# Kernel tuning notes

Measured on AMD Instinct MI355X. Metric: run time of the kernel, lower is better.

## Reference

```python
"""One inference step of a hybrid streaming encoder trunk (DEPTH layers, here 1).

Each layer: RMSNorm -> ONE combined input projection whose columns are split into two
parallel head groups (Hymba style):
  A) chunk-causal multi-scale retention (RetNet, chunkwise-recurrent form), 4 heads
  B) DSA sparse attention: a lightweight indexer picks top-k admissible keys per query,
     then GQA softmax attention over the GATHERED keys, partial rotary (1/4 dims, theta 5e5)
Each branch has its own SiLU gate path (Mamba-block style widening); gated outputs are
concatenated and mixed by ONE output projection; plain residual add; final RMSNorm.
Chunk-causal: frame t reads its own CHUNK=64 chunk and all earlier frames.

Inputs:
  x_prompt   (BATCH, SEQ, D_MODEL)          first SEQ frames of BATCH new streams, positions 0..SEQ-1
  x_sample   (DEC_BATCH, DEC_SEQ, D_MODEL)  next frames of DEC_BATCH running streams, positions PAST_LEN..
  state_ret  (DEPTH, DEC_BATCH, RET_HEADS, RET_HEAD_DIM, RET_HEAD_DIM)  retention state after position PAST_LEN-1
  cache_k    (DEPTH, DEC_BATCH, PAST_LEN, ATT_KV_HEADS, ATT_HEAD_DIM)  rotated attention keys
  cache_v    (DEPTH, DEC_BATCH, PAST_LEN, ATT_KV_HEADS, ATT_HEAD_DIM)  attention values
  cache_kidx (DEPTH, DEC_BATCH, PAST_LEN, IDX_DIM)                     rotated indexer keys
  norm_g (DEPTH, D_MODEL), w_in (DEPTH, D_MODEL, D_IN), ret_gn_g (DEPTH, RET_WIDTH),
  w_out (DEPTH, MIX_WIDTH, D_MODEL), final_g (D_MODEL)
Output tuple:
  (y_prompt        (BATCH, SEQ, D_MODEL),
   y_sample        (DEC_BATCH, DEC_SEQ, D_MODEL),
   state_ret_p     (DEPTH, BATCH, RET_HEADS, RET_HEAD_DIM, RET_HEAD_DIM),
   k_p             (DEPTH, BATCH, SEQ, ATT_KV_HEADS, ATT_HEAD_DIM),
   v_p             (DEPTH, BATCH, SEQ, ATT_KV_HEADS, ATT_HEAD_DIM),
   kidx_p          (DEPTH, BATCH, SEQ, IDX_DIM),
   state_ret_s     (DEPTH, DEC_BATCH, RET_HEADS, RET_HEAD_DIM, RET_HEAD_DIM),
   k_s             (DEPTH, DEC_BATCH, DEC_SEQ, ATT_KV_HEADS, ATT_HEAD_DIM),
   v_s             (DEPTH, DEC_BATCH, DEC_SEQ, ATT_KV_HEADS, ATT_HEAD_DIM),
   kidx_s          (DEPTH, DEC_BATCH, DEC_SEQ, IDX_DIM))
"""
import jax, jax.numpy as jnp
from jax import lax

D_MODEL = 1024
BATCH = 16
SEQ = 2048
DEPTH = 1
DEC_BATCH = 8
DEC_SEQ = 64
PAST_LEN = 2048

CHUNK = 64
QUERY_BLOCK = 128
MIX_WIDTH = D_MODEL
RET_HEADS = 4
RET_HEAD_DIM = MIX_WIDTH // 2 // RET_HEADS
RET_WIDTH = RET_HEADS * RET_HEAD_DIM
RET_ROPE_THETA = 10000.0
ATT_HEADS = 8
ATT_HEAD_DIM = (MIX_WIDTH - RET_WIDTH) // ATT_HEADS
ATT_WIDTH = ATT_HEADS * ATT_HEAD_DIM
ATT_KV_HEADS = 2
ATT_ROT_DIM = ATT_HEAD_DIM // 4
ATT_ROPE_THETA = 500000.0
IDX_HEADS = 8
IDX_DIM = 64
IDX_ROT_DIM = IDX_DIM // 4
MAX_TOPK = 256
NORM_EPS = 1e-6
SPLIT_SIZES = (RET_WIDTH, RET_WIDTH, RET_WIDTH, RET_WIDTH,
               ATT_WIDTH, ATT_KV_HEADS * ATT_HEAD_DIM, ATT_KV_HEADS * ATT_HEAD_DIM, ATT_WIDTH,
               IDX_HEADS * IDX_DIM, IDX_DIM, IDX_HEADS)
D_IN = sum(SPLIT_SIZES)
SPLIT_POINTS = tuple(sum(SPLIT_SIZES[:i + 1]) for i in range(len(SPLIT_SIZES) - 1))


def rmsnorm(x, g):
    xf = x.astype(jnp.float32)
    r = lax.rsqrt(jnp.mean(xf * xf, axis=-1, keepdims=True) + NORM_EPS)
    return (xf * r).astype(x.dtype) * g


def rope(x, pos, rot_dim, theta):
    half = rot_dim // 2
    inv = jnp.power(theta, -jnp.arange(half, dtype=jnp.float32) / half)
    ang = pos.astype(jnp.float32)[:, None] * inv[None, :]
    cos = jnp.cos(ang)[None, :, None, :].astype(x.dtype)
    sin = jnp.sin(ang)[None, :, None, :].astype(x.dtype)
    x1 = x[..., :half]
    x2 = x[..., half:rot_dim]
    return jnp.concatenate([x1 * cos - x2 * sin, x2 * cos + x1 * sin, x[..., rot_dim:]], axis=-1)


def retention(q, k, v, s0):
    """Chunk-causal multi-scale retention: o_n = sum_{m visible} gamma^|n-m| (q_n.k_m) v_m.
    q, k: (B, T, H, dk); v: (B, T, H, dv); s0: (B, H, dk, dv) state after the previous chunk."""
    b, t, h, dk = q.shape
    dv = v.shape[-1]
    c = min(t, CHUNK)
    nc = t // c
    log_gamma = jnp.log1p(-jnp.exp2(-5.0 - jnp.arange(h, dtype=jnp.float32)))
    n = jnp.arange(c, dtype=jnp.float32)
    intra = jnp.exp(log_gamma[:, None, None] * jnp.abs(n[:, None] - n[None, :])).astype(q.dtype)
    to_end = jnp.exp(log_gamma[None, :] * (c - 1.0 - n)[:, None]).astype(q.dtype)
    from_start = jnp.exp(log_gamma[None, :] * (n + 1.0)[:, None]).astype(q.dtype)
    chunk_decay = jnp.exp(log_gamma * c)
    qc = q.reshape(b, nc, c, h, dk)
    kc = k.reshape(b, nc, c, h, dk)
    vc = v.reshape(b, nc, c, h, dv)
    scores = jnp.einsum('bcnhd,bcmhd->bchnm', qc, kc) * intra
    out = jnp.einsum('bchnm,bcmhe->bcnhe', scores, vc)
    kv = jnp.einsum('bcmhd,bcmhe->cbhde', kc * to_end[:, :, None], vc).astype(jnp.float32)

    def step(s, kv_c):
        return s * chunk_decay[None, :, None, None] + kv_c, s

    s_final, s_prev = lax.scan(step, s0.astype(jnp.float32), kv)
    out = out + jnp.einsum('bcnhd,cbhde->bcnhe', qc * from_start[:, :, None], s_prev.astype(q.dtype))
    return out.reshape(b, t, h, dv), s_final.astype(q.dtype)


def dsa_attend(q, qi, wi, qpos, k, v, ki, kpos, topk):
    """Indexer top-k selection then GQA softmax attention over the gathered keys.
    q (B,Q,H,hd), qi (B,Q,HI,di), wi (B,Q,HI), k/v (B,L,KVH,hd), ki (B,L,di)."""
    b, nq, _, hd = q.shape
    logits = jax.nn.relu(jnp.einsum('bqhd,bld->bqhl', qi, ki))
    index = jnp.einsum('bqhl,bqh->bql', logits, wi).astype(jnp.float32)
    admissible = (kpos // CHUNK)[None, :] <= (qpos // CHUNK)[:, None]
    index = jnp.where(admissible[None], index, -jnp.inf)
    top_val, sel = lax.top_k(index, topk)
    valid = jnp.isfinite(top_val)
    gather = jax.vmap(lambda rows, idx: rows[idx])
    kg = gather(k, sel)
    vg = gather(v, sel)
    qg = q.reshape(b, nq, ATT_KV_HEADS, ATT_HEADS // ATT_KV_HEADS, hd)
    s = jnp.einsum('bqkgd,bqnkd->bqkgn', qg, kg).astype(jnp.float32) * (hd ** -0.5)
    s = jnp.where(valid[:, :, None, None, :], s, -jnp.inf)
    p = jax.nn.softmax(s, axis=-1).astype(v.dtype)
    o = jnp.einsum('bqkgn,bqnkd->bqkgd', p, vg)
    return o.reshape(b, nq, ATT_WIDTH)


def mixer_layer(x, pos, ret_state, past_k, past_v, past_ki, norm_g, w_in, ret_gn_g, w_out):
    b, t, _ = x.shape
    h = rmsnorm(x, norm_g)
    proj = jnp.einsum('btd,de->bte', h, w_in)
    rq, rk, rv, rg, aq, ak, av, ag, iq, ik, iw = jnp.split(proj, SPLIT_POINTS, axis=-1)

    rq = rope(rq.reshape(b, t, RET_HEADS, RET_HEAD_DIM), pos, RET_HEAD_DIM, RET_ROPE_THETA)
    rk = rope(rk.reshape(b, t, RET_HEADS, RET_HEAD_DIM), pos, RET_HEAD_DIM, RET_ROPE_THETA) * (RET_HEAD_DIM ** -0.5)
    rv = rv.reshape(b, t, RET_HEADS, RET_HEAD_DIM)
    ro, new_ret = retention(rq, rk, rv, ret_state)
    ro = rmsnorm(ro, ret_gn_g.reshape(RET_HEADS, RET_HEAD_DIM)).reshape(b, t, RET_WIDTH) * jax.nn.silu(rg)

    aq = rope(aq.reshape(b, t, ATT_HEADS, ATT_HEAD_DIM), pos, ATT_ROT_DIM, ATT_ROPE_THETA)
    ak = rope(ak.reshape(b, t, ATT_KV_HEADS, ATT_HEAD_DIM), pos, ATT_ROT_DIM, ATT_ROPE_THETA)
    av = av.reshape(b, t, ATT_KV_HEADS, ATT_HEAD_DIM)
    iq = rope(iq.reshape(b, t, IDX_HEADS, IDX_DIM), pos, IDX_ROT_DIM, ATT_ROPE_THETA)
    ik = rope(ik.reshape(b, t, 1, IDX_DIM), pos, IDX_ROT_DIM, ATT_ROPE_THETA)[:, :, 0]
    iw = iw * (IDX_HEADS ** -0.5 * IDX_DIM ** -0.5)

    if past_k is None:
        n_keys = t
        topk = min(MAX_TOPK, n_keys // 4)
        nb = t // QUERY_BLOCK

        def blocks(a):
            return a.reshape((b, nb, QUERY_BLOCK) + a.shape[2:]).swapaxes(0, 1)

        def attend_block(args):
            qb, qib, wib, posb = args
            return dsa_attend(qb, qib, wib, posb, ak, av, ik, pos, topk)

        ao = lax.map(attend_block, (blocks(aq), blocks(iq), blocks(iw), pos.reshape(nb, QUERY_BLOCK)))
        ao = ao.swapaxes(0, 1).reshape(b, t, ATT_WIDTH)
    else:
        n_keys = past_k.shape[1] + t
        topk = min(MAX_TOPK, n_keys // 4)
        k_all = jnp.concatenate([past_k, ak], axis=1)
        v_all = jnp.concatenate([past_v, av], axis=1)
        ki_all = jnp.concatenate([past_ki, ik], axis=1)
        kpos = jnp.arange(n_keys, dtype=jnp.int32)
        ao = dsa_attend(aq, iq, iw, pos, k_all, v_all, ki_all, kpos, topk)
    ao = ao * jax.nn.silu(ag)

    mix = jnp.einsum('bte,ed->btd', jnp.concatenate([ro, ao], axis=-1), w_out)
    return x + mix, new_ret, ak, av, ik


def setup_inputs(seed: int = 0) -> dict:
    key = jax.random.key(seed)
    ks = jax.random.split(key, 11)
    f32 = jnp.float32
    return {
        'x_prompt': jax.random.normal(ks[0], (BATCH, SEQ, D_MODEL), f32),
        'x_sample': jax.random.normal(ks[1], (DEC_BATCH, DEC_SEQ, D_MODEL), f32),
        'state_ret': 0.05 * jax.random.normal(ks[2], (DEPTH, DEC_BATCH, RET_HEADS, RET_HEAD_DIM, RET_HEAD_DIM), f32),
        'cache_k': jax.random.normal(ks[3], (DEPTH, DEC_BATCH, PAST_LEN, ATT_KV_HEADS, ATT_HEAD_DIM), f32),
        'cache_v': jax.random.normal(ks[4], (DEPTH, DEC_BATCH, PAST_LEN, ATT_KV_HEADS, ATT_HEAD_DIM), f32),
        'cache_kidx': jax.random.normal(ks[5], (DEPTH, DEC_BATCH, PAST_LEN, IDX_DIM), f32),
        'norm_g': 1.0 + 0.05 * jax.random.normal(ks[6], (DEPTH, D_MODEL), f32),
        'w_in': jax.random.normal(ks[7], (DEPTH, D_MODEL, D_IN), f32) * (D_MODEL ** -0.5),
        'ret_gn_g': 1.0 + 0.05 * jax.random.normal(ks[8], (DEPTH, RET_WIDTH), f32),
        'w_out': jax.random.normal(ks[9], (DEPTH, MIX_WIDTH, D_MODEL), f32) * (MIX_WIDTH ** -0.5),
        'final_g': 1.0 + 0.05 * jax.random.normal(ks[10], (D_MODEL,), f32),
    }


def reference(x_prompt, x_sample, state_ret, cache_k, cache_v, cache_kidx, norm_g, w_in, ret_gn_g, w_out, final_g):
    pos_p = jnp.arange(x_prompt.shape[1], dtype=jnp.int32)
    pos_s = PAST_LEN + jnp.arange(x_sample.shape[1], dtype=jnp.int32)
    xp = x_prompt
    xs = x_sample
    ret_p, k_p, v_p, ki_p = [], [], [], []
    ret_s, k_s, v_s, ki_s = [], [], [], []
    for l in range(DEPTH):
        zero_state = jnp.zeros((xp.shape[0], RET_HEADS, RET_HEAD_DIM, RET_HEAD_DIM), xp.dtype)
        xp, sp, kp, vp, ip = mixer_layer(xp, pos_p, zero_state, None, None, None,
                                         norm_g[l], w_in[l], ret_gn_g[l], w_out[l])
        xs, ss, kss, vss, iss = mixer_layer(xs, pos_s, state_ret[l], cache_k[l], cache_v[l], cache_kidx[l],
                                            norm_g[l], w_in[l], ret_gn_g[l], w_out[l])
        ret_p.append(sp); k_p.append(kp); v_p.append(vp); ki_p.append(ip)
        ret_s.append(ss); k_s.append(kss); v_s.append(vss); ki_s.append(iss)
    y_prompt = rmsnorm(xp, final_g)
    y_sample = rmsnorm(xs, final_g)
    return (y_prompt, y_sample,
            jnp.stack(ret_p), jnp.stack(k_p), jnp.stack(v_p), jnp.stack(ki_p),
            jnp.stack(ret_s), jnp.stack(k_s), jnp.stack(v_s), jnp.stack(ki_s))
```

## Files before the change

### kernel.hip

```cpp
#include <hip/hip_runtime.h>
#include <hip/hip_cooperative_groups.h>
#include <stdint.h>
#include <cstdio>
namespace cg = cooperative_groups;

typedef __attribute__((ext_vector_type(8))) short bf16x8;
typedef __attribute__((ext_vector_type(4))) short s16x4;
typedef __attribute__((ext_vector_type(16))) float f32x16;
typedef __attribute__((ext_vector_type(4))) float f32x4;
typedef unsigned short u16;
typedef unsigned long long u64;


#define DI __device__ __forceinline__
#define MFMA32(a, b, c) __builtin_amdgcn_mfma_f32_32x32x16_bf16((a), (b), (c), 0, 0, 0)
#define MFMA16(a, b, c) __builtin_amdgcn_mfma_f32_16x16x32_bf16((a), (b), (c), 0, 0, 0)

#define NTOK 33280
#define NPROMPT 32768
#define LDS_BYTES 163840
#define HALF_LDS 81920
#define LAS __attribute__((address_space(3)))
#define KPITCH 2116

struct Params {
  const float *x_p, *x_s, *state_ret, *cache_k, *cache_v, *cache_kidx, *norm_g, *w_in, *ret_gn_g, *w_out, *final_g;
  float* out;
  unsigned char* ws;
  DI u16* xb() const { return (u16*)(ws + 0ull); }
  DI float* kvT() const { return (float*)(ws + 0ull); }
  DI u16* WtIn() const { return (u16*)(ws + 136314880ull); }
  DI u16* WtOut() const { return (u16*)(ws + 144703488ull); }
  DI u16* qr() const { return (u16*)(ws + 146800640ull); }
  DI u16* kr() const { return (u16*)(ws + 180879360ull); }
  DI u16* sprevT() const { return (u16*)(ws + 214958080ull); }
  DI u16* qi() const { return (u16*)(ws + 214958080ull); }
  DI u16* krT() const { return (u16*)(ws + 249036800ull); }
  DI u16* vrT() const { return (u16*)(ws + 283115520ull); }
  DI u16* gate() const { return (u16*)(ws + 317194240ull); }
  DI u16* mix() const { return (u16*)(ws + 385351680ull); }
  DI u16* qa() const { return (u16*)(ws + 453509120ull); }
  DI u16* kaP() const { return (u16*)(ws + 487587840ull); }
  DI u16* kaS() const { return (u16*)(ws + 495976448ull); }
  DI u16* vaTP() const { return (u16*)(ws + 500301824ull); }
  DI u16* vaTS() const { return (u16*)(ws + 508690432ull); }
  DI u16* kiP() const { return (u16*)(ws + 513015808ull); }
  DI u16* kiS() const { return (u16*)(ws + 517210112ull); }
  DI float* rinv() const { return (float*)(ws + 519372800ull); }
  DI float* wi() const { return (float*)(ws + 519505920ull); }
  DI float* cosR() const { return (float*)(ws + 520570880ull); }
  DI float* sinR() const { return (float*)(ws + 521111552ull); }
  DI float* cosA() const { return (float*)(ws + 521652224ull); }
  DI float* sinA() const { return (float*)(ws + 521719808ull); }
  DI unsigned* bar() const { return (unsigned*)(ws + 530573312ull); }
  DI u64* maskbits() const { return (u64*)(ws + 521787392ull); }
};

#define OUT_Y 0
#define OUT_STP (34078720)
#define OUT_KP (OUT_STP + 1048576)
#define OUT_VP (OUT_KP + 4194304)
#define OUT_KIP (OUT_VP + 4194304)
#define OUT_STS (OUT_KIP + 2097152)
#define OUT_KS (OUT_STS + 524288)
#define OUT_VS (OUT_KS + 65536)
#define OUT_KIS (OUT_VS + 65536)

typedef __bf16 bf16x2_t __attribute__((ext_vector_type(2)));
typedef float f32x2_t __attribute__((ext_vector_type(2)));
typedef unsigned u32x4_t __attribute__((ext_vector_type(4)));
typedef unsigned u32x2_t __attribute__((ext_vector_type(2)));
DI unsigned pk2(float a, float b) { f32x2_t v = {a, b}; bf16x2_t r = __builtin_convertvector(v, bf16x2_t); return __builtin_bit_cast(unsigned, r); }
DI u16 f2bf(float x) { return (u16)(pk2(x, x) & 0xffffu); }
DI bf16x8 ldg8(const u16* p) { return *(const bf16x8*)p; }
DI s16x4 ldg4(const u16* p) { return *(const s16x4*)p; }
DI float siluf(float x) { return x / (1.f + __expf(-x)); }
DI int crow(int reg, int hh) { return (reg & 3) + 8 * (reg >> 2) + 4 * hh; }
DI const float* xrow(const Params& p, int g) { return g < NPROMPT ? p.x_p + (size_t)g * 1024 : p.x_s + (size_t)(g - NPROMPT) * 1024; }
DI float log2gamma(int h) { return log1pf(-exp2f(-5.f - (float)h)) * 1.4426950408889634f; }
DI bf16x8 pack8(float a0, float a1, float a2, float a3, float a4, float a5, float a6, float a7) {
  u32x4_t v = {pk2(a0, a1), pk2(a2, a3), pk2(a4, a5), pk2(a6, a7)};
  return __builtin_bit_cast(bf16x8, v);
}
DI s16x4 pack4(f32x4 v) { u32x2_t o = {pk2(v[0], v[1]), pk2(v[2], v[3])}; return __builtin_bit_cast(s16x4, o); }
DI int wave_sum(int v) {
  v += __builtin_amdgcn_update_dpp(0, v, 0xB1, 0xf, 0xf, false);
  v += __builtin_amdgcn_update_dpp(0, v, 0x4E, 0xf, 0xf, false);
  v += __builtin_amdgcn_update_dpp(0, v, 0x124, 0xf, 0xf, false);
  v += __builtin_amdgcn_update_dpp(0, v, 0x128, 0xf, 0xf, false);
  return __builtin_amdgcn_readlane(v, 0) + __builtin_amdgcn_readlane(v, 16) + __builtin_amdgcn_readlane(v, 32) + __builtin_amdgcn_readlane(v, 48);
}
DI f32x16 zero16() { f32x16 z; for (int i = 0; i < 16; ++i) z[i] = 0.f; return z; }

#define XB_TMO      128
#define XB_XCNT(j)  (256  + 64 * (j))
#define XB_XSUB(j)  (1280 + 64 * (j))
#define XB_XGEN(j)  (2304 + 64 * (j))
#define XB_TOP      3328
#define XB_TOPGEN   3392
#define XB_WG(i)    (3456 + 64 * (i))
#define XCD_BAR_WORDS (3456 + 64 * 256)
#define XB_SPIN_CAP (1u << 18)
DI unsigned xb_ld(unsigned* p) { return __hip_atomic_load(p, __ATOMIC_RELAXED, __HIP_MEMORY_SCOPE_AGENT); }
DI unsigned xb_add(unsigned* p, unsigned v) { return __hip_atomic_fetch_add(p, v, __ATOMIC_RELAXED, __HIP_MEMORY_SCOPE_AGENT); }
DI unsigned xb_xcc_id() { return (unsigned)__builtin_amdgcn_s_getreg((3 << 11) | 20) & 0xFu; }
#define XB_SPIN(cond, bar) do { unsigned _sp = 0; while (cond) { __builtin_amdgcn_s_sleep(1); \
    if ((++_sp & 255u) == 0u) { if (xb_ld(&(bar)[XB_TMO])) break; if (_sp > XB_SPIN_CAP) { atomicAdd(&(bar)[XB_TMO], 1u); break; } } } } while (0)
DI void xcd_barrier_complete(unsigned* bar, unsigned x, unsigned& nloc, unsigned& nx) {
  const unsigned G = gridDim.x * gridDim.y * gridDim.z;
  unsigned sum, cnt, mine, sp = 0u;
  for (;;) {
    sum = 0u; cnt = 0u; mine = 0u;
#pragma unroll
    for (unsigned j = 0; j < 16; ++j) { const unsigned c = xb_ld(&bar[XB_XCNT(j)]); sum += c; cnt += (c > 0u) ? 1u : 0u; mine = (j == x) ? c : mine; }
    if (sum == G) break;
    __builtin_amdgcn_s_sleep(1);
    if ((++sp & 255u) == 0u) { if (xb_ld(&bar[XB_TMO])) break; if (sp > XB_SPIN_CAP) { atomicAdd(&bar[XB_TMO], 1u); break; } }
  }
  nloc = mine > 0u ? mine : 1u; nx = cnt > 0u ? cnt : 1u;
}
DI void xcd_barrier(unsigned* bar) {
  asm volatile("s_waitcnt vmcnt(0)" ::: "memory");
  __syncthreads();
  if (threadIdx.x == 0) {
    __builtin_amdgcn_s_waitcnt(0);
    const unsigned x = xb_xcc_id();
    unsigned* slot = &bar[XB_WG(blockIdx.x)];
    unsigned nloc = xb_ld(slot), nx = xb_ld(slot + 1);
    if (nloc == 0u) { xcd_barrier_complete(bar, x, nloc, nx); __hip_atomic_store(slot, nloc, __ATOMIC_RELAXED, __HIP_MEMORY_SCOPE_AGENT); __hip_atomic_store(slot + 1, nx, __ATOMIC_RELAXED, __HIP_MEMORY_SCOPE_AGENT); }
    const unsigned old = xb_add(&bar[XB_XSUB(x)], 1u);
    const unsigned gen = old / nloc;
    if (old + 1u == (gen + 1u) * nloc) {
      __builtin_amdgcn_fence(__ATOMIC_RELEASE, "agent");
      asm volatile("s_waitcnt vmcnt(0)" ::: "memory");
      const unsigned og = xb_add(&bar[XB_TOP], 1u);
      const unsigned tg = og / nx;
      if (og + 1u == (tg + 1u) * nx) xb_add(&bar[XB_TOPGEN], 1u);
      else XB_SPIN(xb_ld(&bar[XB_TOPGEN]) == tg, bar);
      __builtin_amdgcn_fence(__ATOMIC_ACQUIRE, "agent");
      xb_add(&bar[XB_XGEN(x)], 1u);
      asm volatile("s_waitcnt vmcnt(0)" ::: "memory");
    } else {
      XB_SPIN(xb_ld(&bar[XB_XGEN(x)]) == gen, bar);
      __builtin_amdgcn_fence(__ATOMIC_ACQUIRE, "agent");
      asm volatile("s_waitcnt vmcnt(0)" ::: "memory");
    }
  }
  __syncthreads();
}

DI void phase_prep(const Params& p, int tid) {
  const int gt = blockIdx.x * 512 + tid, GT = gridDim.x * 512;
  const int lane = tid & 63;
  for (int row0 = (gt >> 6) * 2; row0 < NTOK; row0 += (GT >> 6) * 2) {
    f32x4 v[2][4];
#pragma unroll
    for (int rr = 0; rr < 2; ++rr) {
      const float* sp = xrow(p, row0 + rr);
#pragma unroll
      for (int i = 0; i < 4; ++i) v[rr][i] = *(const f32x4*)(sp + i * 256 + lane * 4);
    }
#pragma unroll
    for (int rr = 0; rr < 2; ++rr) {
      float ss = 0.f;
#pragma unroll
      for (int i = 0; i < 4; ++i) ss += v[rr][i][0] * v[rr][i][0] + v[rr][i][1] * v[rr][i][1] + v[rr][i][2] * v[rr][i][2] + v[rr][i][3] * v[rr][i][3];
#pragma unroll
      for (int o = 32; o >= 1; o >>= 1) ss += __shfl_xor(ss, o);
#pragma unroll
      for (int i = 0; i < 4; ++i) *(s16x4*)(p.xb() + (size_t)(row0 + rr) * 1024 + i * 256 + lane * 4) = pack4(v[rr][i]);
      if (lane == 0) p.rinv()[row0 + rr] = rsqrtf(ss * (1.f / 1024.f) + 1e-6f);
    }
  }
  for (int i = gt; i < 4096 * 128; i += GT) {
    int n = i & 4095, kg = i >> 12;
    int sc = n;
    if (n < 1024) { const int P = n & 127; sc = (n & ~127) + 64 * ((P >> 4) & 1) + 16 * (P >> 5) + (P & 15); }
    float a[8];
#pragma unroll
    for (int j = 0; j < 8; ++j) a[j] = (n < 3912) ? p.w_in[(size_t)(kg * 8 + j) * 3912 + sc] * p.norm_g[kg * 8 + j] : 0.f;
    *(bf16x8*)(p.WtIn() + (size_t)n * 1024 + kg * 8) = pack8(a[0], a[1], a[2], a[3], a[4], a[5], a[6], a[7]);
  }
  for (int i = gt; i < 1024 * 128; i += GT) {
    int n = i % 1024, kg = i / 1024;
    float a[8];
#pragma unroll
    for (int j = 0; j < 8; ++j) a[j] = p.w_out[(size_t)(kg * 8 + j) * 1024 + n];
    *(bf16x8*)(p.WtOut() + (size_t)n * 1024 + kg * 8) = pack8(a[0], a[1], a[2], a[3], a[4], a[5], a[6], a[7]);
  }
  for (int i = gt; i < 2112 * 64; i += GT) {
    int pos = i >> 6, k = i & 63;
    float inv = powf(10000.f, -(float)k / 64.f);
    float ang = (float)pos * inv;
    p.cosR()[i] = cosf(ang); p.sinR()[i] = sinf(ang);
  }
  for (int i = gt; i < 2112 * 8; i += GT) {
    int pos = i >> 3, k = i & 7;
    float inv = powf(500000.f, -(float)k / 8.f);
    float ang = (float)pos * inv;
    p.cosA()[i] = cosf(ang); p.sinA()[i] = sinf(ang);
  }
  for (int i = gt; i < 8 * 2048 * 2 * 8; i += GT) {
    int dg = i & 7, kvh = (i >> 3) & 1, t = (i >> 4) & 2047, b = i >> 15;
    const float* s = p.cache_k + ((size_t)(b * 2048 + t) * 2 + kvh) * 64 + dg * 8;
    *(bf16x8*)(p.kaS() + ((size_t)(b * 2 + kvh) * 2112 + t) * 64 + dg * 8) = pack8(s[0], s[1], s[2], s[3], s[4], s[5], s[6], s[7]);
  }
  for (int i = gt; i < 8 * 2 * 256 * 64; i += GT) {
    int d = i & 63, tg = (i >> 6) & 255, kvh = (i >> 14) & 1, b = i >> 15;
    float a[8];
#pragma unroll
    for (int j = 0; j < 8; ++j) a[j] = p.cache_v[((size_t)(b * 2048 + tg * 8 + j) * 2 + kvh) * 64 + d];
    *(bf16x8*)(p.vaTS() + ((size_t)(b * 2 + kvh) * 64 + d) * 2112 + tg * 8) = pack8(a[0], a[1], a[2], a[3], a[4], a[5], a[6], a[7]);
  }
  for (int i = gt; i < 8 * 2048 * 8; i += GT) {
    int dg = i & 7, t = (i >> 3) & 2047, b = i >> 14;
    const float* s = p.cache_kidx + (size_t)(b * 2048 + t) * 64 + dg * 8;
    *(bf16x8*)(p.kiS() + ((size_t)b * 2112 + t) * 64 + dg * 8) = pack8(s[0], s[1], s[2], s[3], s[4], s[5], s[6], s[7]);
  }
}

namespace pg8 {
constexpr int BM = 256, BK = 64, HALF = 128, HTB = HALF * BK * 2, STAGE_BYTES = 8 * HTB, NXCD = 8, WGM = 8;
DI int lds_byte(int r, int c) { const int st = (r >> 4) * 2 + (c >> 5), rr = r & 15, cc = c & 31, ob = rr * 64 + cc * 2; return st * 1024 + (ob ^ (((ob >> 9) & 1) << 5)); }
DI void stage_rc(int b, int& R, int& C) { const int st = b / 1024, sb = b % 1024, swz = sb ^ (((sb >> 9) & 1) << 5); R = (st >> 1) * 16 + swz / 64; C = (st & 1) * 32 + (swz % 64) / 2; }
struct Unit { int pm, pn; };
struct Gemm { const u16* A; const u16* Bt; int M, N, K; };
struct StaticOrder {
  int nM, nN, nwg, G, c; unsigned long long permtab;
  DI void init(int M, int N, int G_, int c_) { nM = M / BM; nN = N / BM; nwg = nM * nN; G = G_; c = c_; permtab = 0xFEDCBA9876543210ull; }
  DI bool next(int i, Unit& u) const {
    const long L = (long)i * G + c; if (L >= nwg) return false;
    int wgid = (int)L; { const int q = nwg / NXCD, r = nwg % NXCD, xcd = wgid % NXCD, off = wgid / NXCD; wgid = (xcd < r ? xcd * (q + 1) : r * (q + 1) + (xcd - r) * q) + off; }
    const int nig = WGM * nN, gid = wgid / nig, fm = gid * WGM, gsz = (nM - fm) < WGM ? (nM - fm) : WGM;
    u.pm = fm + ((wgid % nig) % gsz); u.pn = (int)((permtab >> (4 * ((wgid % nig) / gsz))) & 15ull); return true;
  }
};
template <class Epi>
DI void gemm_phase(LAS unsigned char* lds, const Gemm g, const StaticOrder& S, const Epi& E) {
  int tid = threadIdx.x; asm volatile("" : "+v"(tid));
  const int wid = __builtin_amdgcn_readfirstlane(tid >> 6), lane = tid & 63, wr = wid >> 2, wc = wid & 3, fr = lane & 15, fq = lane >> 4;
  const int K = g.K, nt = K / BK;
  unsigned voffA[2], voffB[2];
#pragma unroll
  for (int i = 0; i < 2; ++i) { int R, C; stage_rc(tid * 16 + i * 8192, R, C); voffA[i] = (unsigned)(R * K + C) * 2u; voffB[i] = voffA[i]; }
  const size_t kstep = (size_t)(BK * 2);
  const size_t hstep = (size_t)HALF * K * 2;
  const size_t tstep = 2 * hstep;
  const unsigned ldsw = (unsigned)wid * 1024u;
  const int aoff = lds_byte(wr * 64 + fr, fq * 8), boff = lds_byte(wc * 32 + fr, fq * 8);
#define PG8_SA(b, h) (((b) * 2 + (h)) * HTB)
#define PG8_SB(b, h) ((4 + (b) * 2 + (h)) * HTB)
#define PG8_STAGE(bufoff, gbase, voff) do { _Pragma("unroll") for (int _i = 0; _i < 2; ++_i) \
    __builtin_amdgcn_global_load_lds((const unsigned*)((const char*)(gbase) + (voff)[_i]), (LAS unsigned*)(lds + (bufoff) + ldsw + _i * 8192), 16, 0, 0); } while (0)
#define PG8_LDA(dst, b, h) do { _Pragma("unroll") for (int m = 0; m < 4; ++m) _Pragma("unroll") for (int k = 0; k < 2; ++k) dst[m][k] = *(const LAS bf16x8*)(lds + PG8_SA(b, h) + aoff + m * 2048 + k * 1024); } while (0)
#define PG8_LDB(dst, b, h) do { _Pragma("unroll") for (int n = 0; n < 2; ++n) _Pragma("unroll") for (int k = 0; k < 2; ++k) dst[n][k] = *(const LAS bf16x8*)(lds + PG8_SB(b, h) + boff + n * 2048 + k * 1024); } while (0)
#define PG8_MMA(ai, bj, At, Bt) do { __builtin_amdgcn_s_setprio(1); _Pragma("unroll") for (int m = 0; m < 4; ++m) _Pragma("unroll") for (int n = 0; n < 2; ++n) _Pragma("unroll") for (int k = 0; k < 2; ++k) \
    acc[ai][bj][m][n] = __builtin_amdgcn_mfma_f32_16x16x32_bf16(Bt[n][k], At[m][k], acc[ai][bj][m][n], 0, 0, 0); __builtin_amdgcn_s_setprio(0); } while (0)
#define PG8_WAIT_V(n) asm volatile("s_waitcnt vmcnt(" #n ")" ::: "memory")
#define PG8_WAIT_L(n) asm volatile("s_waitcnt lgkmcnt(" #n ")" ::: "memory")
#define PG8_BAR __builtin_amdgcn_s_barrier()
#define PG8_SCHED __builtin_amdgcn_sched_barrier(0)
  Unit cur, nxt; int ui = 0;
  if (!S.next(0, cur)) return;
  f32x4 acc[2][2][4][2];
#pragma unroll
  for (int a = 0; a < 2; ++a)
#pragma unroll
    for (int b = 0; b < 2; ++b)
#pragma unroll
      for (int m = 0; m < 4; ++m)
#pragma unroll
        for (int n = 0; n < 2; ++n) acc[a][b][m][n] = (f32x4){0.f, 0.f, 0.f, 0.f};
  bf16x8 At[4][2], B0[2][2], B1[2][2];
  const char* cA = (const char*)g.A + (size_t)cur.pm * tstep; const char* cB = (const char*)g.Bt + (size_t)cur.pn * tstep;
  PG8_STAGE(PG8_SB(0, 0), cB, voffB); PG8_STAGE(PG8_SA(0, 0), cA, voffA); PG8_STAGE(PG8_SB(0, 1), cB + hstep, voffB); PG8_STAGE(PG8_SA(0, 1), cA + hstep, voffA);
  if (wr == 1) PG8_BAR;
  PG8_WAIT_V(4); PG8_BAR;
  PG8_STAGE(PG8_SB(1, 0), cB + kstep, voffB); PG8_STAGE(PG8_SA(1, 0), cA + kstep, voffA); PG8_STAGE(PG8_SB(1, 1), cB + hstep + kstep, voffB);
  PG8_WAIT_V(6); PG8_BAR;
  for (;;) {
    const bool has_next = S.next(ui + 1, nxt);
    const char* nA = has_next ? (const char*)g.A + (size_t)nxt.pm * tstep : cA; const char* nB = has_next ? (const char*)g.Bt + (size_t)nxt.pn * tstep : cB;
#ifndef REPK
#define REPK 1
#endif
    for (int rk = 0; rk < REPK; ++rk) {
    const char* nA2 = (rk == REPK - 1) ? nA : cA; const char* nB2 = (rk == REPK - 1) ? nB : cB;
    for (int t = 0; t < nt; t += 2) {
      const bool last = (t == nt - 2);
      const char* a1 = cA + (size_t)(t + 1) * kstep;
      const char* a2 = last ? nA2 : cA + (size_t)(t + 2) * kstep; const char* b2 = last ? nB2 : cB + (size_t)(t + 2) * kstep;
      const char* a3 = a2 + kstep; const char* b3 = b2 + kstep;
      PG8_LDB(B0, 0, 0); PG8_SCHED; PG8_LDA(At, 0, 0); PG8_STAGE(PG8_SA(1, 1), a1 + hstep, voffA);
      PG8_WAIT_L(8); PG8_BAR; PG8_WAIT_L(0); PG8_MMA(0, 0, At, B0); PG8_BAR; PG8_SCHED;
      PG8_LDB(B1, 0, 1); PG8_STAGE(PG8_SB(0, 0), b2, voffB);
      PG8_BAR; PG8_WAIT_L(0); PG8_MMA(0, 1, At, B1); PG8_BAR;
      PG8_LDA(At, 0, 1); PG8_STAGE(PG8_SA(0, 0), a2, voffA);
      PG8_BAR; PG8_WAIT_L(0); PG8_MMA(1, 0, At, B0); PG8_BAR; PG8_SCHED;
      PG8_STAGE(PG8_SB(0, 1), b2 + hstep, voffB);
      PG8_WAIT_V(6); PG8_BAR; PG8_MMA(1, 1, At, B1); PG8_BAR;
      PG8_LDB(B0, 1, 0); PG8_SCHED; PG8_LDA(At, 1, 0); PG8_STAGE(PG8_SA(0, 1), a2 + hstep, voffA);
      PG8_WAIT_L(8); PG8_BAR; PG8_WAIT_L(0); PG8_MMA(0, 0, At, B0); PG8_BAR; PG8_SCHED;
      PG8_LDB(B1, 1, 1); PG8_STAGE(PG8_SB(1, 0), b3, voffB);
      PG8_BAR; PG8_WAIT_L(0); PG8_MMA(0, 1, At, B1); PG8_BAR;
      PG8_LDA(At, 1, 1); PG8_STAGE(PG8_SA(1, 0), a3, voffA);
      PG8_BAR; PG8_WAIT_L(0); PG8_MMA(1, 0, At, B0); PG8_BAR; PG8_SCHED;
      PG8_STAGE(PG8_SB(1, 1), b3 + hstep, voffB);
      PG8_WAIT_V(6); PG8_BAR; PG8_MMA(1, 1, At, B1); PG8_BAR;
    }
    }
    {
      Unit eu = cur; int ewr = wr, ewc = wc, efr = fr, efq = fq;
      asm volatile("" : "+s"(eu.pm), "+s"(eu.pn), "+s"(ewr), "+s"(ewc), "+v"(efr), "+v"(efq));
#ifndef REPEPI
#define REPEPI 1
#endif
      for (int re = 0; re < REPEPI; ++re) E(acc, eu, ewr, ewc, efr, efq, re);
    }
    if (!has_next) break;
#pragma unroll
    for (int a = 0; a < 2; ++a)
#pragma unroll
      for (int b = 0; b < 2; ++b)
#pragma unroll
        for (int m = 0; m < 4; ++m)
#pragma unroll
          for (int n = 0; n < 2; ++n) acc[a][b][m][n] = (f32x4){0.f, 0.f, 0.f, 0.f};
    cur = nxt; cA = nA; cB = nB; ++ui;
  }
  PG8_WAIT_V(0);
  if (wr == 0) PG8_BAR;
  PG8_BAR;
#undef PG8_SA
#undef PG8_SB
#undef PG8_STAGE
#undef PG8_LDA
#undef PG8_LDB
#undef PG8_MMA
#undef PG8_WAIT_V
#undef PG8_WAIT_L
#undef PG8_BAR
#undef PG8_SCHED
}
}


struct Epi1 {
  Params p; u16* tl;
  DI void flush_T(int lane, u16* dstbase, size_t fstride, const int* fmap_kind, int wc) const {}
  DI void operator()(f32x4 (&acc)[2][2][4][2], const pg8::Unit& u, int wr, int wc, int fr, int fq, int re) const {
#pragma unroll
    for (int ai = 0; ai < 2; ++ai)
#pragma unroll
      for (int m = 0; m < 4; ++m) {
        const float rv = re ? 1.f : (1.f / REPK) * p.rinv()[u.pm * 256 + ai * 128 + wr * 64 + 16 * m + fr];
#pragma unroll
        for (int bj = 0; bj < 2; ++bj)
#pragma unroll
          for (int n = 0; n < 2; ++n) acc[ai][bj][m][n] *= rv;
      }
    asm volatile("" ::: "memory");
    const bool samp = (u.pm * 256 >= NPROMPT);
#pragma unroll
    for (int bj = 0; bj < 2; ++bj) {
      const int blk = u.pn * 2 + bj;
      if (blk == 31) continue;
#pragma unroll
      for (int ai = 0; ai < 2; ++ai) {
        asm volatile("" : "+v"(fr), "+v"(fq));
        const int lane = fr + 16 * fq;
        const int P0 = 32 * wc + 4 * fq;
        const int R0 = u.pm * 256 + ai * 128 + wr * 64;
        int b, tb;
        if (!samp) { b = R0 >> 11; tb = R0 & 2047; } else { b = (R0 - NPROMPT) >> 6; tb = 0; }
        const int posb = samp ? 2048 : tb;
        const int T = samp ? 64 : 2048;
        if (blk < 8) {
          const int head = blk & 3;
          const int f0 = 16 * wc + 4 * fq;
          const float l2g = log2gamma(head);
#pragma unroll
          for (int m = 0; m < 4; ++m) {
            __builtin_amdgcn_sched_barrier(0);
            const int rr = 16 * m + fr, g = R0 + rr, pos = posb + rr;
            const f32x4 v0 = acc[ai][bj][m][0], v1 = acc[ai][bj][m][1];
            const f32x4 cs = *(const f32x4*)(p.cosR() + pos * 64 + f0), sn = *(const f32x4*)(p.sinR() + pos * 64 + f0);
            f32x4 o0 = v0 * cs - v1 * sn, o1 = v1 * cs + v0 * sn;
            if (blk < 4) {
              *(s16x4*)(p.qr() + (unsigned)g * 512 + head * 128 + f0) = pack4(o0);
              *(s16x4*)(p.qr() + (unsigned)g * 512 + head * 128 + 64 + f0) = pack4(o1);
            } else {
              o0 *= 0.08838834764831845f; o1 *= 0.08838834764831845f;
              *(s16x4*)(p.kr() + (unsigned)g * 512 + head * 128 + f0) = pack4(o0);
              *(s16x4*)(p.kr() + (unsigned)g * 512 + head * 128 + 64 + f0) = pack4(o1);
              const float dec = exp2f((float)(63 - (rr & 63)) * l2g);
#pragma unroll
              for (int j = 0; j < 4; ++j) {
                tl[(4 * fq + j) * 64 + rr] = f2bf(o0[j] * dec);
                tl[(16 + 4 * fq + j) * 64 + rr] = f2bf(o1[j] * dec);
              }
            }
          }
          if (blk >= 4) {
#pragma unroll
            for (int i = 0; i < 4; ++i) {
              const int id = lane + 64 * i, cp = id >> 3, tg = id & 7;
              const bf16x8 v = *(const bf16x8*)(tl + cp * 64 + tg * 8);
              const int f = 64 * (cp >> 4) + 16 * wc + (cp & 15);
              u16* dst = samp ? p.krT() + (unsigned)64 * 128 * 2048 + ((unsigned)(b * 4 + head) * 128 + f) * 64 + tg * 8
                              : p.krT() + ((unsigned)(b * 4 + head) * 128 + f) * 2048 + tb + tg * 8;
              *(bf16x8*)dst = v;
            }
          }
        } else if (blk < 12 || blk == 21) {
#pragma unroll
          for (int m = 0; m < 4; ++m) {
            __builtin_amdgcn_sched_barrier(0);
            const int rr = 16 * m + fr, g = R0 + rr;
#pragma unroll
            for (int n = 0; n < 2; ++n) {
              const f32x4 v = acc[ai][bj][m][n];
              if (blk == 21) {
                float* o = samp ? p.out + OUT_VS + (unsigned)(g - NPROMPT) * 128 + P0 + 16 * n : p.out + OUT_VP + (unsigned)g * 128 + P0 + 16 * n;
                *(f32x4*)o = v;
              }
#pragma unroll
              for (int j = 0; j < 4; ++j) tl[(16 * n + 4 * fq + j) * 64 + rr] = f2bf(v[j]);
            }
          }
#pragma unroll
          for (int i = 0; i < 4; ++i) {
            const int id = lane + 64 * i, cp = id >> 3, tg = id & 7;
            const bf16x8 v = *(const bf16x8*)(tl + cp * 64 + tg * 8);
            const int f = 32 * wc + cp;
            u16* dst;
            if (blk < 12) {
              const int head = blk & 3;
              dst = samp ? p.vrT() + (unsigned)64 * 128 * 2048 + ((unsigned)(b * 4 + head) * 128 + f) * 64 + tg * 8
                         : p.vrT() + ((unsigned)(b * 4 + head) * 128 + f) * 2048 + tb + tg * 8;
            } else {
              const int kvh = f >> 6, d = f & 63;
              dst = samp ? p.vaTS() + ((unsigned)(b * 2 + kvh) * 64 + d) * 2112 + 2048 + tg * 8
                         : p.vaTP() + ((unsigned)(b * 2 + kvh) * 64 + d) * 2048 + tb + tg * 8;
            }
            *(bf16x8*)dst = v;
          }
        } else if ((blk >= 12 && blk < 16) || (blk >= 22 && blk < 26)) {
          const int colbase = (blk < 16) ? (blk - 12) * 128 : 512 + (blk - 22) * 128;
#pragma unroll
          for (int m = 0; m < 4; ++m) {
            __builtin_amdgcn_sched_barrier(0);
            const int g = R0 + 16 * m + fr;
#pragma unroll
            for (int n = 0; n < 2; ++n) {
              f32x4 v = acc[ai][bj][m][n];
              v[0] = siluf(v[0]); v[1] = siluf(v[1]); v[2] = siluf(v[2]); v[3] = siluf(v[3]);
              *(s16x4*)(p.gate() + (unsigned)g * 1024 + colbase + P0 + 16 * n) = pack4(v);
            }
          }
        } else {
          const bool ropew = ((wc & 1) == 0) && !(blk == 30 && wc >= 2);
#pragma unroll
          for (int m = 0; m < 4; ++m) {
            __builtin_amdgcn_sched_barrier(0);
            const int rr = 16 * m + fr, g = R0 + rr, pos = posb + rr;
            f32x4 v0 = acc[ai][bj][m][0];
            const f32x4 v1 = acc[ai][bj][m][1];
            if (ropew) {
              f32x4 pr;
              pr[0] = __shfl_xor(v0[0], 32); pr[1] = __shfl_xor(v0[1], 32); pr[2] = __shfl_xor(v0[2], 32); pr[3] = __shfl_xor(v0[3], 32);
              const f32x4 cs = *(const f32x4*)(p.cosA() + pos * 8 + 4 * (fq & 1)), sn = *(const f32x4*)(p.sinA() + pos * 8 + 4 * (fq & 1));
              v0 = (fq < 2) ? v0 * cs - pr * sn : v0 * cs + pr * sn;
            }
            if (blk < 20) {
              const float sc = 0.125f * 1.4426950408889634f;
              *(s16x4*)(p.qa() + (unsigned)g * 512 + (blk - 16) * 128 + P0) = pack4(v0 * sc);
              *(s16x4*)(p.qa() + (unsigned)g * 512 + (blk - 16) * 128 + P0 + 16) = pack4(v1 * sc);
            } else if (blk == 20) {
              float* o = samp ? p.out + OUT_KS + (unsigned)(g - NPROMPT) * 128 + P0 : p.out + OUT_KP + (unsigned)g * 128 + P0;
              *(f32x4*)o = v0; *(f32x4*)(o + 16) = v1;
              const int kvh = wc >> 1, d = P0 & 63;
              u16* dst = samp ? p.kaS() + ((unsigned)(b * 2 + kvh) * 2112 + 2048 + rr) * 64 + d
                              : p.kaP() + ((unsigned)(b * 2 + kvh) * 2048 + tb + rr) * 64 + d;
              *(s16x4*)dst = pack4(v0); *(s16x4*)(dst + 16) = pack4(v1);
            } else if (blk < 30) {
              *(s16x4*)(p.qi() + (unsigned)g * 512 + (blk - 26) * 128 + P0) = pack4(v0);
              *(s16x4*)(p.qi() + (unsigned)g * 512 + (blk - 26) * 128 + P0 + 16) = pack4(v1);
            } else {
              if (wc < 2) {
                float* o = samp ? p.out + OUT_KIS + (unsigned)(g - NPROMPT) * 64 + P0 : p.out + OUT_KIP + (unsigned)g * 64 + P0;
                *(f32x4*)o = v0; *(f32x4*)(o + 16) = v1;
                u16* dst = samp ? p.kiS() + ((unsigned)b * 2112 + 2048 + rr) * 64 + P0 : p.kiP() + ((unsigned)b * 2048 + tb + rr) * 64 + P0;
                *(s16x4*)dst = pack4(v0); *(s16x4*)(dst + 16) = pack4(v1);
              } else if (wc == 2 && fq < 2) {
                *(f32x4*)(p.wi() + (unsigned)g * 8 + 4 * fq) = v0 * 0.044194173824159216f;
              }
            }
          }
        }
      }
    }
  }
};

DI unsigned hx_w(int row, int c8) { return (unsigned)(row * 256 + ((c8 ^ ((row & 15) << 1)) << 3)); }
DI unsigned hx_r(int row, int c16) { return (unsigned)(row * 256 + ((c16 ^ (row & 15)) << 4)); }
#define EPI_BAR() asm volatile("s_waitcnt lgkmcnt(0)\n\ts_barrier" ::: "memory")

struct Epi2 {
  Params p; unsigned char* hl;
  DI void operator()(f32x4 (&acc)[2][2][4][2], const pg8::Unit& u, int wr, int wc, int fr, int fq, int re) const {
    u16* z = p.gate();
    const int lane = fr + 16 * fq;
#pragma unroll
    for (int ai = 0; ai < 2; ++ai)
#pragma unroll
      for (int bj = 0; bj < 2; ++bj) {
#pragma unroll
        for (int m = 0; m < 4; ++m)
#pragma unroll
          for (int n = 0; n < 2; ++n)
            *(s16x4*)(hl + hx_w(16 * m + fr, 8 * wc + 4 * n + fq)) = pack4(acc[ai][bj][m][n] * (1.f / REPK));
        EPI_BAR();
        const unsigned R0 = u.pm * 256 + ai * 128 + wr * 64;
        const unsigned cb = u.pn * 256 + bj * 128;
#pragma unroll
        for (int i = 0; i < 4; ++i) {
          const int row = 16 * wc + 4 * i + (lane >> 4), c16 = lane & 15;
          const bf16x8 v = *(const bf16x8*)(hl + hx_r(row, c16));
          *(bf16x8*)(z + (R0 + row) * 1024u + cb + c16 * 8) = v;
        }
        EPI_BAR();
      }
  }
};

DI void ret_kv_item(const Params& p, int item, int tid) {
  const int lane = tid & 63, w = tid >> 6, r = lane & 31, hh = lane >> 5;
  const u16 *kT, *vT; int T, c;
  if (item < 2048) { const int bh = item >> 5; c = item & 31; T = 2048; kT = p.krT() + (size_t)bh * 128 * 2048; vT = p.vrT() + (size_t)bh * 128 * 2048; }
  else { const int bh = item - 2048; c = 0; T = 64; kT = p.krT() + (size_t)64 * 128 * 2048 + (size_t)bh * 128 * 64; vT = p.vrT() + (size_t)64 * 128 * 2048 + (size_t)bh * 128 * 64; }
  const int e0 = (w & 1) * 64, d0 = (w >> 1) * 64;
  f32x16 acc[2][2];
  acc[0][0] = zero16(); acc[0][1] = zero16(); acc[1][0] = zero16(); acc[1][1] = zero16();
#pragma unroll
  for (int ks = 0; ks < 4; ++ks) {
    bf16x8 a0 = ldg8(vT + (size_t)(e0 + r) * T + c * 64 + ks * 16 + hh * 8);
    bf16x8 a1 = ldg8(vT + (size_t)(e0 + 32 + r) * T + c * 64 + ks * 16 + hh * 8);
    bf16x8 b0 = ldg8(kT + (size_t)(d0 + r) * T + c * 64 + ks * 16 + hh * 8);
    bf16x8 b1 = ldg8(kT + (size_t)(d0 + 32 + r) * T + c * 64 + ks * 16 + hh * 8);
    acc[0][0] = MFMA32(a0, b0, acc[0][0]);
    acc[0][1] = MFMA32(a0, b1, acc[0][1]);
    acc[1][0] = MFMA32(a1, b0, acc[1][0]);
    acc[1][1] = MFMA32(a1, b1, acc[1][1]);
  }
  float* o = p.kvT() + (size_t)item * 16384;
#pragma unroll
  for (int a = 0; a < 2; ++a)
#pragma unroll
    for (int b = 0; b < 2; ++b)
#pragma unroll
      for (int i = 0; i < 16; ++i)
        o[(e0 + a * 32 + crow(i, hh)) * 128 + d0 + b * 32 + r] = acc[a][b][i];
}

template <int NS>
DI void select_query(const u16* krow, int nj, int lane, u64* dst) {
  unsigned key[NS];
#pragma unroll
  for (int j = 0; j < NS; ++j) { const unsigned k = krow[j * 64 + lane]; key[j] = (j < nj) ? k : 0u; }
  constexpr int NP = (NS + 1) / 2;
  unsigned pk[NP];
#pragma unroll
  for (int i = 0; i < NP; ++i) pk[i] = key[2 * i] | ((2 * i + 1 < NS ? key[2 * i + 1] : 0u) << 16);
  unsigned prefix = 0;
  int cntp = 0;
  const unsigned ones = 0x00010001u;
  for (int bit = 15; bit >= 0; --bit) {
    const unsigned cand = prefix | (1u << bit);
    const unsigned c1 = cand - 1u;
    const unsigned cv = c1 | (c1 << 16);
    unsigned acc0 = 0, acc1 = 0;
#pragma unroll
    for (int i = 0; i < NP; ++i) {
      unsigned d, m;
      asm("v_pk_sub_u16 %0, %1, %2 clamp" : "=v"(d) : "v"(pk[i]), "v"(cv));
      asm("v_pk_min_u16 %0, %1, %2" : "=v"(m) : "v"(d), "v"(ones));
      if (i & 1) acc1 += m; else acc0 += m;
    }
    const unsigned a = acc0 + acc1;
    const int cnt = wave_sum((int)((a & 0xffffu) + (a >> 16)));
    if (cnt >= 256) { prefix = cand; cntp = cnt; }
    if (cnt == 256) break;
  }
  int wlo = 0, whi = 0;
  if (cntp == 256) {
#pragma unroll
    for (int j = 0; j < NS; ++j) {
      const u64 sm = __ballot(key[j] >= prefix);
      if (lane == j) { wlo = (int)(unsigned)sm; whi = (int)(unsigned)(sm >> 32); }
    }
  } else {
    int cgt = 0;
#pragma unroll
    for (int j = 0; j < NS; ++j) cgt += (key[j] > prefix) ? 1 : 0;
    cgt = wave_sum(cgt);
    const int rneed = 256 - cgt;
    int running = 0;
    const u64 lt = (1ull << lane) - 1ull;
#pragma unroll
    for (int j = 0; j < NS; ++j) {
      const bool eq = key[j] == prefix;
      const u64 em = __ballot(eq);
      const int rank = running + __popcll(em & lt);
      const bool sel = (key[j] > prefix) || (eq && rank < rneed);
      const u64 sm = __ballot(sel);
      if (lane == j) { wlo = (int)(unsigned)sm; whi = (int)(unsigned)(sm >> 32); }
      running += __popcll(em);
    }
  }
  if (lane < nj) dst[lane] = ((u64)(unsigned)whi << 32) | (u64)(unsigned)wlo;
}

DI void idx_item(const Params& p, unsigned char* lds, int tid, bool samp, int b, int grp) {
  const int lane = tid & 63, w = tid >> 6;
  const int t0 = grp * 16;
  int L, g0; const u16* ki;
  if (!samp) { const int c = t0 >> 6; L = (c + 1) * 64; g0 = b * 2048 + t0; ki = p.kiP() + (size_t)b * 2048 * 64; }
  else { L = 2112; g0 = NPROMPT + b * 64 + t0; ki = p.kiS() + (size_t)b * 2112 * 64; }
  const int nj = L >> 6;
  if (L <= 256) {
    for (int qq = 0; qq < 4; ++qq) {
      const int q = w * 4 + qq;
      if (lane < nj) p.maskbits()[(size_t)(g0 + q) * 33 + lane] = ~0ull;
    }
    return;
  }
  u16* keys = (u16*)lds;
#ifndef REPMF
#define REPMF 1
#endif
#ifndef REPSEL
#define REPSEL 1
#endif
#ifndef REPKV
#define REPKV 1
#endif
  for (int rmf = 0; rmf < REPMF; ++rmf) {
    const int qn = lane & 15, quad = lane >> 4;
    bf16x8 qf[8][2];
    float wv[8];
#pragma unroll
    for (int h = 0; h < 8; ++h) {
      qf[h][0] = ldg8(p.qi() + (size_t)(g0 + qn) * 512 + h * 64 + quad * 8);
      qf[h][1] = ldg8(p.qi() + (size_t)(g0 + qn) * 512 + h * 64 + 32 + quad * 8);
      wv[h] = p.wi()[(size_t)(g0 + qn) * 8 + h];
    }
    bf16x8 A0[4], A1[4], N0[4], N1[4];
#pragma unroll
    for (int i = 0; i < 4; ++i) {
      const int kt = w + 4 * i;
      A0[i] = ldg8(ki + (size_t)(kt * 16 + qn) * 64 + quad * 8);
      A1[i] = ldg8(ki + (size_t)(kt * 16 + qn) * 64 + 32 + quad * 8);
    }
    for (int base = 0; base < nj; base += 4) {
#pragma unroll
      for (int i = 0; i < 4; ++i) {
        const int t = base + 4 + i;
        if (t < nj) {
          const int kt = w + 4 * t;
          N0[i] = ldg8(ki + (size_t)(kt * 16 + qn) * 64 + quad * 8);
          N1[i] = ldg8(ki + (size_t)(kt * 16 + qn) * 64 + 32 + quad * 8);
        }
      }
#pragma unroll
      for (int i = 0; i < 4; ++i) {
        const int t = base + i;
        if (t < nj) {
          const int kt = w + 4 * t;
          float idx[4] = {0.f, 0.f, 0.f, 0.f};
#pragma unroll
          for (int h = 0; h < 8; ++h) {
            f32x4 acc = {0.f, 0.f, 0.f, 0.f};
            acc = MFMA16(A0[i], qf[h][0], acc);
            acc = MFMA16(A1[i], qf[h][1], acc);
#pragma unroll
            for (int e = 0; e < 4; ++e) idx[e] += fmaxf(acc[e], 0.f) * wv[h];
          }
          s16x4 kv;
#pragma unroll
          for (int e = 0; e < 4; ++e) {
            _Float16 hv = (_Float16)idx[e];
            u16 bits = __builtin_bit_cast(u16, hv);
            kv[e] = (short)((bits & 0x8000) ? (u16)~bits : (u16)(bits | 0x8000));
          }
          *(s16x4*)(keys + qn * KPITCH + kt * 16 + quad * 4) = kv;
        }
      }
#pragma unroll
      for (int i = 0; i < 4; ++i) { A0[i] = N0[i]; A1[i] = N1[i]; }
    }
  }
  __syncthreads();
  for (int qq = 0; qq < 4 * REPSEL; ++qq) {
    const int q = w * 4 + (qq & 3);
    const u16* krow = keys + q * KPITCH;
    u64* dst = p.maskbits() + (size_t)(g0 + q) * 33;
    if (nj <= 8) select_query<8>(krow, nj, lane, dst);
    else if (nj <= 16) select_query<16>(krow, nj, lane, dst);
    else if (nj <= 24) select_query<24>(krow, nj, lane, dst);
    else select_query<33>(krow, nj, lane, dst);
  }
  __syncthreads();
}

DI void scan_item(const Params& p, int item, int tid) {
  if (item < 1024) {
    const int bh = item >> 4, slab = item & 15;
    const int idx = slab * 1024 + tid * 4;
    const int h = bh & 3;
    const float cd = exp2f(64.f * log2gamma(h));
    f32x4 s = {0.f, 0.f, 0.f, 0.f};
    for (int c = 0; c < 32; ++c) {
      const size_t base = (size_t)(bh * 32 + c) * 16384 + idx;
      s16x4 o = pack4(s);
      *(s16x4*)(p.sprevT() + base) = o;
      f32x4 kv = *(const f32x4*)(p.kvT() + base);
      s = s * cd + kv;
    }
    const int e = idx >> 7, d = idx & 127;
    float* o = p.out + OUT_STP + (size_t)bh * 16384;
#pragma unroll
    for (int j = 0; j < 4; ++j) o[(d + j) * 128 + e] = s[j];
  } else {
    const int it = item - 1024;
    const int bh = it >> 4, slab = it & 15;
    const int idx = slab * 1024 + tid * 4;
    const int h = bh & 3;
    const float cd = exp2f(64.f * log2gamma(h));
    const int e = idx >> 7, d = idx & 127;
    const float* s0 = p.state_ret + (size_t)bh * 16384;
    f32x4 s;
#pragma unroll
    for (int j = 0; j < 4; ++j) s[j] = s0[(d + j) * 128 + e];
    const size_t base = (size_t)(2048 + bh) * 16384 + idx;
    s16x4 o = pack4(s);
    *(s16x4*)(p.sprevT() + base) = o;
    f32x4 kv = *(const f32x4*)(p.kvT() + base);
    s = s * cd + kv;
    float* oo = p.out + OUT_STS + (size_t)bh * 16384;
#pragma unroll
    for (int j = 0; j < 4; ++j) oo[(d + j) * 128 + e] = s[j];
  }
}

DI void attn_item(const Params& p, unsigned char* lds, int tid, bool samp, int b, int c, int kvh, int qh) {
  const int lane = tid & 63, w = tid >> 6, r = lane & 31, hh = lane >> 5;
  const int T = samp ? 2112 : 2048;
  const int nkt = samp ? 33 : c + 1;
  const int g0 = (samp ? NPROMPT + b * 64 : b * 2048 + c * 64) + qh * 32;
  const u16* K = samp ? p.kaS() + (size_t)(b * 2 + kvh) * 2112 * 64 : p.kaP() + (size_t)(b * 2 + kvh) * 2048 * 64;
  const u16* VT = samp ? p.vaTS() + (size_t)(b * 2 + kvh) * 64 * 2112 : p.vaTP() + (size_t)(b * 2 + kvh) * 64 * 2048;
  const int head = kvh * 4 + w;
  u16* Ks = (u16*)lds;
  u16* Vs = Ks + 64 * 72;
  u64* mL = (u64*)(lds + 2 * 9216);
  for (int i = tid; i < 32 * 33; i += 256) mL[i] = p.maskbits()[(size_t)g0 * 33 + i];
  bf16x8 qf[4];
#pragma unroll
  for (int ks = 0; ks < 4; ++ks) qf[ks] = ldg8(p.qa() + (size_t)(g0 + r) * 512 + head * 64 + ks * 16 + hh * 8);
  f32x16 O[2];
  O[0] = zero16(); O[1] = zero16();
  float mrun = -1e30f, lrun = 0.f;
  const int lrow = tid >> 3, lch = tid & 7;
  bf16x8 pk0, pk1, pv0, pv1, nk0, nk1, nv0, nv1;
  pk0 = ldg8(K + (size_t)(lrow)*64 + lch * 8);
  pk1 = ldg8(K + (size_t)(lrow + 32) * 64 + lch * 8);
  pv0 = ldg8(VT + (size_t)(lrow)*T + lch * 8);
  pv1 = ldg8(VT + (size_t)(lrow + 32) * T + lch * 8);
  nk0 = pk0; nk1 = pk1; nv0 = pv0; nv1 = pv1;
  if (nkt > 1) {
    nk0 = ldg8(K + (size_t)(64 + lrow) * 64 + lch * 8);
    nk1 = ldg8(K + (size_t)(64 + lrow + 32) * 64 + lch * 8);
    nv0 = ldg8(VT + (size_t)(lrow)*T + 64 + lch * 8);
    nv1 = ldg8(VT + (size_t)(lrow + 32) * T + 64 + lch * 8);
  }
  for (int kt = 0; kt < nkt; ++kt) {
    __syncthreads();
    *(bf16x8*)(Ks + lrow * 72 + lch * 8) = pk0;
    *(bf16x8*)(Ks + (lrow + 32) * 72 + lch * 8) = pk1;
    *(bf16x8*)(Vs + lrow * 72 + lch * 8) = pv0;
    *(bf16x8*)(Vs + (lrow + 32) * 72 + lch * 8) = pv1;
    __syncthreads();
    pk0 = nk0; pk1 = nk1; pv0 = nv0; pv1 = nv1;
    if (kt + 2 < nkt) {
      nk0 = ldg8(K + (size_t)((kt + 2) * 64 + lrow) * 64 + lch * 8);
      nk1 = ldg8(K + (size_t)((kt + 2) * 64 + lrow + 32) * 64 + lch * 8);
      nv0 = ldg8(VT + (size_t)(lrow)*T + (kt + 2) * 64 + lch * 8);
      nv1 = ldg8(VT + (size_t)(lrow + 32) * T + (kt + 2) * 64 + lch * 8);
    }
    f32x16 S[2];
#pragma unroll
    for (int st = 0; st < 2; ++st) {
      S[st] = zero16();
#pragma unroll
      for (int ks = 0; ks < 4; ++ks) {
        bf16x8 kf = *(const bf16x8*)(Ks + (st * 32 + r) * 72 + ks * 16 + hh * 8);
        S[st] = MFMA32(kf, qf[ks], S[st]);
      }
    }
    const u64 W = mL[r * 33 + kt];
    const int wl = (int)(((unsigned)W) >> (4 * hh)), wh = (int)(((unsigned)(W >> 32)) >> (4 * hh));
    float mx = fmaxf(S[0][0], S[1][0]);
#pragma unroll
    for (int i = 1; i < 16; ++i) mx = fmaxf(mx, fmaxf(S[0][i], S[1][i]));
    mx = fmaxf(mx, __shfl_xor(mx, 32));
    const float mn = fmaxf(mrun, mx);
    const float alpha = __builtin_amdgcn_exp2f(mrun - mn);
    const bool resc = __any(mn != mrun);
    mrun = mn;
    float ls = 0.f;
#pragma unroll
    for (int st = 0; st < 2; ++st)
#pragma unroll
      for (int i = 0; i < 16; ++i) {
        const int keep = __builtin_amdgcn_sbfe(st ? wh : wl, (i & 3) + 8 * (i >> 2), 1);
        const float pvv = __int_as_float(__float_as_int(__builtin_amdgcn_exp2f(S[st][i] - mn)) & keep);
        S[st][i] = pvv;
        ls += pvv;
      }
    lrun = lrun * alpha + ls;
    if (resc) {
#pragma unroll
      for (int dt = 0; dt < 2; ++dt)
#pragma unroll
        for (int i = 0; i < 16; ++i) O[dt][i] *= alpha;
    }
#pragma unroll
    for (int st = 0; st < 2; ++st)
#pragma unroll
      for (int s2 = 0; s2 < 2; ++s2) {
        bf16x8 pf = pack8(S[st][8 * s2 + 0], S[st][8 * s2 + 1], S[st][8 * s2 + 2], S[st][8 * s2 + 3],
                          S[st][8 * s2 + 4], S[st][8 * s2 + 5], S[st][8 * s2 + 6], S[st][8 * s2 + 7]);
#pragma unroll
        for (int dt = 0; dt < 2; ++dt) {
          s16x4 lo = *(const s16x4*)(Vs + (dt * 32 + r) * 72 + st * 32 + 16 * s2 + 4 * hh);
          s16x4 hi = *(const s16x4*)(Vs + (dt * 32 + r) * 72 + st * 32 + 16 * s2 + 8 + 4 * hh);
          bf16x8 vf = __builtin_shufflevector(lo, hi, 0, 1, 2, 3, 4, 5, 6, 7);
          O[dt] = MFMA32(vf, pf, O[dt]);
        }
      }
  }
  {
    float lt = lrun + __shfl_xor(lrun, 32);
    const float inv = 1.f / lt;
    const u16* grow = p.gate() + (size_t)(g0 + r) * 1024 + 512 + head * 64;
    u16* mrow = p.mix() + (size_t)(g0 + r) * 1024 + 512 + head * 64;
#pragma unroll
    for (int dt = 0; dt < 2; ++dt)
#pragma unroll
      for (int q4 = 0; q4 < 4; ++q4) {
        const int d = dt * 32 + 8 * q4 + 4 * hh;
        s16x4 gv = *(const s16x4*)(grow + d);
        f32x4 of;
#pragma unroll
        for (int j = 0; j < 4; ++j) {
          const float gf = __uint_as_float(((unsigned)(u16)gv[j]) << 16);
          of[j] = O[dt][q4 * 4 + j] * inv * gf;
        }
        *(s16x4*)(mrow + d) = pack4(of);
      }
  }
  __syncthreads();
}

DI void ret_out_item(const Params& p, unsigned char* lds, int item, int tid) {
  const int lane = tid & 63, w = tid >> 6, r = lane & 31, hh = lane >> 5;
  int bh, c, T, g0; const u16* vT;
  if (item < 2048) { bh = item >> 5; c = item & 31; T = 2048; g0 = (bh >> 2) * 2048 + c * 64; vT = p.vrT() + (size_t)bh * 128 * 2048; }
  else { bh = item - 2048; c = 0; T = 64; g0 = NPROMPT + (bh >> 2) * 64; vT = p.vrT() + (size_t)64 * 128 * 2048 + (size_t)bh * 128 * 64; }
  const int h = bh & 3;
  const float l2g = log2gamma(h);
  const int nt = w & 1, eh = w >> 1;
  const int n = nt * 32 + r;
  bf16x8 qf[8];
#pragma unroll
  for (int ks = 0; ks < 8; ++ks) qf[ks] = ldg8(p.qr() + (size_t)(g0 + n) * 512 + h * 128 + ks * 16 + hh * 8);
  bf16x8 pf[2][2];
#pragma unroll
  for (int mt = 0; mt < 2; ++mt) {
    f32x16 S = zero16();
#pragma unroll
    for (int ks = 0; ks < 8; ++ks) {
      bf16x8 kf = ldg8(p.kr() + (size_t)(g0 + mt * 32 + r) * 512 + h * 128 + ks * 16 + hh * 8);
      S = MFMA32(kf, qf[ks], S);
    }
#pragma unroll
    for (int i = 0; i < 16; ++i) {
      const int m = mt * 32 + crow(i, hh);
      const int dd = n > m ? n - m : m - n;
      S[i] *= exp2f((float)dd * l2g);
    }
    pf[mt][0] = pack8(S[0], S[1], S[2], S[3], S[4], S[5], S[6], S[7]);
    pf[mt][1] = pack8(S[8], S[9], S[10], S[11], S[12], S[13], S[14], S[15]);
  }
  const float fs = exp2f((float)(n + 1) * l2g);
  const u16* sp = p.sprevT() + (size_t)item * 16384;
  f32x16 tot[2];
  float ss = 0.f;
#pragma unroll
  for (int et = 0; et < 2; ++et) {
    const int e = (2 * eh + et) * 32 + r;
    f32x16 Oi = zero16(), X = zero16();
#pragma unroll
    for (int mt = 0; mt < 2; ++mt)
#pragma unroll
      for (int s2 = 0; s2 < 2; ++s2) {
        const u16* vp = vT + (size_t)e * T + c * 64 + mt * 32 + 16 * s2 + 4 * hh;
        s16x4 lo = ldg4(vp), hi = ldg4(vp + 8);
        bf16x8 vf = __builtin_shufflevector(lo, hi, 0, 1, 2, 3, 4, 5, 6, 7);
        Oi = MFMA32(vf, pf[mt][s2], Oi);
      }
#pragma unroll
    for (int ks = 0; ks < 8; ++ks) {
      bf16x8 sf = ldg8(sp + (size_t)e * 128 + ks * 16 + hh * 8);
      X = MFMA32(sf, qf[ks], X);
    }
#pragma unroll
    for (int i = 0; i < 16; ++i) { const float t = Oi[i] + X[i] * fs; tot[et][i] = t; ss += t * t; }
  }
  ss += __shfl_xor(ss, 32);
  float* red = (float*)lds;
  __syncthreads();
  if (hh == 0) red[w * 32 + r] = ss;
  __syncthreads();
  const float tsum = red[w * 32 + r] + red[(w ^ 2) * 32 + r];
  const float rinv = rsqrtf(tsum * (1.f / 128.f) + 1e-6f);
  const u16* grow = p.gate() + (size_t)(g0 + n) * 1024 + h * 128;
  u16* mrow = p.mix() + (size_t)(g0 + n) * 1024 + h * 128;
#pragma unroll
  for (int et = 0; et < 2; ++et)
#pragma unroll
    for (int q4 = 0; q4 < 4; ++q4) {
      const int e = (2 * eh + et) * 32 + 8 * q4 + 4 * hh;
      s16x4 gv = *(const s16x4*)(grow + e);
      f32x4 gg = *(const f32x4*)(p.ret_gn_g + h * 128 + e);
      f32x4 of;
#pragma unroll
      for (int j = 0; j < 4; ++j) {
        const float gf = __uint_as_float(((unsigned)(u16)gv[j]) << 16);
        of[j] = tot[et][q4 * 4 + j] * rinv * gg[j] * gf;
      }
      *(s16x4*)(mrow + e) = pack4(of);
    }
}

DI void phase_final(const Params& p, int tid) {
  const int gt = blockIdx.x * 512 + tid, GT = gridDim.x * 512;
  const int lane = tid & 63;
  for (int row0 = (gt >> 6) * 2; row0 < NTOK; row0 += (GT >> 6) * 2) {
    f32x4 v[2][4];
    s16x4 zz[2][4];
#pragma unroll
    for (int rr = 0; rr < 2; ++rr) {
      const float* xr = xrow(p, row0 + rr);
      const u16* zr = p.gate() + (size_t)(row0 + rr) * 1024;
#pragma unroll
      for (int i = 0; i < 4; ++i) { v[rr][i] = *(const f32x4*)(xr + i * 256 + lane * 4); zz[rr][i] = *(const s16x4*)(zr + i * 256 + lane * 4); }
    }
    f32x4 g[4];
#pragma unroll
    for (int i = 0; i < 4; ++i) g[i] = *(const f32x4*)(p.final_g + i * 256 + lane * 4);
#pragma unroll
    for (int rr = 0; rr < 2; ++rr) {
      float ss = 0.f;
#pragma unroll
      for (int i = 0; i < 4; ++i) {
#pragma unroll
        for (int j = 0; j < 4; ++j) v[rr][i][j] += __uint_as_float(((unsigned)(u16)zz[rr][i][j]) << 16);
        ss += v[rr][i][0] * v[rr][i][0] + v[rr][i][1] * v[rr][i][1] + v[rr][i][2] * v[rr][i][2] + v[rr][i][3] * v[rr][i][3];
      }
#pragma unroll
      for (int o = 32; o >= 1; o >>= 1) ss += __shfl_xor(ss, o);
      const float rv = rsqrtf(ss * (1.f / 1024.f) + 1e-6f);
      float* y = p.out + OUT_Y + (size_t)(row0 + rr) * 1024;
#pragma unroll
      for (int i = 0; i < 4; ++i) *(f32x4*)(y + i * 256 + lane * 4) = v[rr][i] * rv * g[i];
    }
  }
}

#ifndef REP0
#define REP0 1
#endif
#ifndef REP1
#define REP1 1
#endif
#ifndef REP2
#define REP2 1
#endif
#ifndef REP3
#define REP3 1
#endif
#ifndef REP4
#define REP4 1
#endif
#ifndef REP5
#define REP5 1
#endif
__global__ void __launch_bounds__(512, 2) fwd_megakernel(Params p) {
  __shared__ __attribute__((aligned(16))) unsigned char lds[LDS_BYTES];
  cg::grid_group grid = cg::this_grid();
#define FRESH_TID() int tid = threadIdx.x; asm volatile("" : "+v"(tid)); const int half = tid >> 8, htid = tid & 255; unsigned char* ldsh = lds + half * HALF_LDS; (void)htid; (void)ldsh;
  if (p.out == nullptr) grid.sync();
  if (threadIdx.x == 0) (void)xb_add(&p.bar()[XB_XCNT(xb_xcc_id())], 1u);
  for (int rep = 0; rep < REP0; ++rep) {
  { FRESH_TID(); phase_prep(p, tid); }
  xcd_barrier(p.bar());
  }
  for (int rep = 0; rep < REP1; ++rep) {
  {
    FRESH_TID();
    pg8::Gemm g; g.A = p.xb(); g.Bt = p.WtIn(); g.M = NTOK; g.N = 4096; g.K = 1024;
    pg8::StaticOrder S; S.init(g.M, g.N, (int)gridDim.x, (int)blockIdx.x); S.permtab = 0xEFBCD87694105A32ull;
    Epi1 E; E.p = p; E.tl = (u16*)(lds + pg8::STAGE_BYTES + (tid >> 6) * 4096);
    pg8::gemm_phase<Epi1>((LAS unsigned char*)lds, g, S, E);
  }
  xcd_barrier(p.bar());
  }
  for (int rep = 0; rep < REP2; ++rep) {
  {
    FRESH_TID();
    for (int it0 = blockIdx.x * 2; it0 < 2080 + 2080; it0 += gridDim.x * 2) {
      const int it = it0 + half;
      int ht = htid; asm volatile("" : "+v"(ht));
      if (it < 2080) {
        const bool samp = it < 32;
        const int j = it - 32;
        const int c = 31 - (j >> 6);
        const int b = samp ? (it >> 2) : ((j & 63) >> 2);
        const int grp = samp ? (it & 3) : (c * 4 + (j & 3));
        idx_item(p, ldsh, ht, samp, b, grp);
      } else { for (int rkv = 0; rkv < REPKV; ++rkv) ret_kv_item(p, it - 2080, ht); }
    }
  }
  xcd_barrier(p.bar());
  }
  for (int rep = 0; rep < REP3; ++rep) {
  {
    FRESH_TID();
    for (int it0 = blockIdx.x * 2; it0 < 1056 + 1536; it0 += gridDim.x * 2) {
      const int it = it0 + half;
      int ht = htid; asm volatile("" : "+v"(ht));
      if (it < 1056) {
        const bool samp = it < 32;
        const int j = it - 32;
        int c = samp ? 0 : 31 - (j >> 6);
        int b = samp ? (it >> 2) : ((j & 63) >> 2);
        int kvh = (it >> 1) & 1;
        if (!samp && gridDim.x == 256) {
          const int jb = (j >> 1) & 255, rnd = j >> 9;
          const int xcd = jb & 7, ii = jb >> 3;
          b = 2 * xcd + (ii & 1); kvh = (ii >> 1) & 1; c = 31 - rnd * 8 - (ii >> 2);
        }
        attn_item(p, ldsh, ht, samp, b, c, kvh, it & 1);
      } else scan_item(p, it - 1056, ht);
    }
  }
  xcd_barrier(p.bar());
  }
  for (int rep = 0; rep < REP4; ++rep) {
  {
    FRESH_TID();
    for (int it0 = blockIdx.x * 2; it0 < 2080 + 1024; it0 += gridDim.x * 2) {
      const int it = it0 + half;
      int ht = htid; asm volatile("" : "+v"(ht));
      if (it < 2080) ret_out_item(p, ldsh, it, ht);
      else {
        const int ia = it - 2080 + 1056;
        const int j = ia - 32;
        int c = 31 - (j >> 6);
        int b = (j & 63) >> 2;
        int kvh = (ia >> 1) & 1;
        if (gridDim.x == 256) {
          const int jb = (j >> 1) & 255, rnd = j >> 9;
          const int xcd = jb & 7, ii = jb >> 3;
          b = 2 * xcd + (ii & 1); kvh = (ii >> 1) & 1; c = 31 - rnd * 8 - (ii >> 2);
        }
        attn_item(p, ldsh, ht, false, b, c, kvh, ia & 1);
      }
    }
  }
  xcd_barrier(p.bar());
  }
  for (int rep = 0; rep < REP5; ++rep) {
  {
    pg8::Gemm g; g.A = p.mix(); g.Bt = p.WtOut(); g.M = NTOK; g.N = 1024; g.K = 1024;
    pg8::StaticOrder S; S.init(g.M, g.N, (int)gridDim.x, (int)blockIdx.x);
    int tid2 = threadIdx.x; asm volatile("" : "+v"(tid2));
    Epi2 E; E.p = p; E.hl = lds + pg8::STAGE_BYTES + (tid2 >> 8) * 16384;
    pg8::gemm_phase<Epi2>((LAS unsigned char*)lds, g, S, E);
  }
  xcd_barrier(p.bar());
  }
  { FRESH_TID(); phase_final(p, tid); }
}

extern "C" void kernel_launch(void* const* d_in, const int* in_sizes, int n_in, void* d_out, int out_size, void* d_ws,
                              size_t ws_size, hipStream_t stream) {
  static int grid_blocks = 0;
  if (!grid_blocks) {
    int dev = 0, cus = 0, per_cu = 0;
    (void)hipGetDevice(&dev);
    (void)hipDeviceGetAttribute(&cus, hipDeviceAttributeMultiprocessorCount, dev);
    (void)hipOccupancyMaxActiveBlocksPerMultiprocessor(&per_cu, fwd_megakernel, 512, 0);
    if (per_cu < 1) per_cu = 1;
    if (per_cu > 1) per_cu = 1;
    grid_blocks = cus * per_cu;
  }
  Params p{};
  p.x_p = (const float*)d_in[0]; p.x_s = (const float*)d_in[1]; p.state_ret = (const float*)d_in[2];
  p.cache_k = (const float*)d_in[3]; p.cache_v = (const float*)d_in[4]; p.cache_kidx = (const float*)d_in[5];
  p.norm_g = (const float*)d_in[6]; p.w_in = (const float*)d_in[7]; p.ret_gn_g = (const float*)d_in[8];
  p.w_out = (const float*)d_in[9]; p.final_g = (const float*)d_in[10];
  p.out = (float*)d_out;
  p.ws = (unsigned char*)d_ws;
  (void)hipMemsetAsync((unsigned char*)d_ws + 530573312ull, 0, (size_t)XCD_BAR_WORDS * 4, stream);
  void* args[] = {&p};
  hipError_t e = hipLaunchCooperativeKernel((void*)fwd_megakernel, dim3(grid_blocks), dim3(512), args, 0, stream);
  if (e != hipSuccess) fprintf(stderr, "cooperative launch failed: %s (grid %d)\n", hipGetErrorString(e), grid_blocks);
}
```

Measured before the change: 1.207 ms.

## Restructure input-GEMM epilogue with LDS-staged coalesced stores and batch loads

The first GEMM's epilogue is split into a compute pass (rotary, scaling, SiLU in registers) and an emit pass. The emit pass stages results through swizzled LDS tiles so global stores become 16-byte coalesced rows, and the rope cos/sin tables are loaded once per row half. Several smaller changes ride along: a cheaper SiLU built from exp2/rcp intrinsics, thread indices derived from wave id and mbcnt, clamped branch-free indexer prefetch, batched loads in the retention scan, and gate loads hoisted ahead of use. The price is extra LDS barriers per epilogue block and more register pressure.

```diff
diff --git a/kernel.hip b/kernel.hip
--- a/kernel.hip
+++ b/kernel.hip
@@ -74,7 +74,8 @@
 DI u16 f2bf(float x) { return (u16)(pk2(x, x) & 0xffffu); }
 DI bf16x8 ldg8(const u16* p) { return *(const bf16x8*)p; }
 DI s16x4 ldg4(const u16* p) { return *(const s16x4*)p; }
-DI float siluf(float x) { return x / (1.f + __expf(-x)); }
+DI float siluf(float x) { return x * __builtin_amdgcn_rcpf(1.f + __builtin_amdgcn_exp2f(-1.4426950408889634f * x)); }
+DI int lane_id() { return (int)__builtin_amdgcn_mbcnt_hi(~0u, __builtin_amdgcn_mbcnt_lo(~0u, 0u)); }
 DI int crow(int reg, int hh) { return (reg & 3) + 8 * (reg >> 2) + 4 * hh; }
 DI const float* xrow(const Params& p, int g) { return g < NPROMPT ? p.x_p + (size_t)g * 1024 : p.x_s + (size_t)(g - NPROMPT) * 1024; }
 DI float log2gamma(int h) { return log1pf(-exp2f(-5.f - (float)h)) * 1.4426950408889634f; }
@@ -119,10 +120,10 @@
   }
   nloc = mine > 0u ? mine : 1u; nx = cnt > 0u ? cnt : 1u;
 }
-DI void xcd_barrier(unsigned* bar) {
+DI void xcd_barrier(unsigned* bar, int wave_id) {
   asm volatile("s_waitcnt vmcnt(0)" ::: "memory");
   __syncthreads();
-  if (threadIdx.x == 0) {
+  if (wave_id == 0 && lane_id() == 0) {
     __builtin_amdgcn_s_waitcnt(0);
     const unsigned x = xb_xcc_id();
     unsigned* slot = &bar[XB_WG(blockIdx.x)];
@@ -236,9 +237,9 @@
   }
 };
 template <class Epi>
-DI void gemm_phase(LAS unsigned char* lds, const Gemm g, const StaticOrder& S, const Epi& E) {
-  int tid = threadIdx.x; asm volatile("" : "+v"(tid));
-  const int wid = __builtin_amdgcn_readfirstlane(tid >> 6), lane = tid & 63, wr = wid >> 2, wc = wid & 3, fr = lane & 15, fq = lane >> 4;
+DI void gemm_phase(LAS unsigned char* lds, const Gemm g, const StaticOrder& S, const Epi& E, int wave_id) {
+  const int wid = wave_id; int lane = lane_id(); asm volatile("" : "+v"(lane)); const int tid = wid * 64 + lane;
+  const int wr = wid >> 2, wc = wid & 3, fr = lane & 15, fq = lane >> 4;
   const int K = g.K, nt = K / BK;
   unsigned voffA[2], voffB[2];
 #pragma unroll
@@ -310,8 +311,9 @@
     }
     }
     {
-      Unit eu = cur; int ewr = wr, ewc = wc, efr = fr, efq = fq;
-      asm volatile("" : "+s"(eu.pm), "+s"(eu.pn), "+s"(ewr), "+s"(ewc), "+v"(efr), "+v"(efq));
+      Unit eu = cur; int ewr = wr, ewc = wc; int el = lane_id();
+      asm volatile("" : "+s"(eu.pm), "+s"(eu.pn), "+s"(ewr), "+s"(ewc), "+v"(el));
+      int efr = el & 15, efq = el >> 4;
 #ifndef REPEPI
 #define REPEPI 1
 #endif
@@ -345,167 +347,191 @@
 }
 
 
-struct Epi1 {
-  Params p; u16* tl;
-  DI void flush_T(int lane, u16* dstbase, size_t fstride, const int* fmap_kind, int wc) const {}
-  DI void operator()(f32x4 (&acc)[2][2][4][2], const pg8::Unit& u, int wr, int wc, int fr, int fq, int re) const {
-#pragma unroll
-    for (int ai = 0; ai < 2; ++ai)
-#pragma unroll
-      for (int m = 0; m < 4; ++m) {
-        const float rv = re ? 1.f : (1.f / REPK) * p.rinv()[u.pm * 256 + ai * 128 + wr * 64 + 16 * m + fr];
-#pragma unroll
-        for (int bj = 0; bj < 2; ++bj)
-#pragma unroll
-          for (int n = 0; n < 2; ++n) acc[ai][bj][m][n] *= rv;
-      }
-    asm volatile("" ::: "memory");
-    const bool samp = (u.pm * 256 >= NPROMPT);
-#pragma unroll
-    for (int bj = 0; bj < 2; ++bj) {
-      const int blk = u.pn * 2 + bj;
-      if (blk == 31) continue;
-#pragma unroll
-      for (int ai = 0; ai < 2; ++ai) {
-        asm volatile("" : "+v"(fr), "+v"(fq));
-        const int lane = fr + 16 * fq;
-        const int P0 = 32 * wc + 4 * fq;
-        const int R0 = u.pm * 256 + ai * 128 + wr * 64;
-        int b, tb;
-        if (!samp) { b = R0 >> 11; tb = R0 & 2047; } else { b = (R0 - NPROMPT) >> 6; tb = 0; }
-        const int posb = samp ? 2048 : tb;
-        const int T = samp ? 64 : 2048;
-        if (blk < 8) {
-          const int head = blk & 3;
-          const int f0 = 16 * wc + 4 * fq;
-          const float l2g = log2gamma(head);
-#pragma unroll
-          for (int m = 0; m < 4; ++m) {
-            __builtin_amdgcn_sched_barrier(0);
-            const int rr = 16 * m + fr, g = R0 + rr, pos = posb + rr;
-            const f32x4 v0 = acc[ai][bj][m][0], v1 = acc[ai][bj][m][1];
-            const f32x4 cs = *(const f32x4*)(p.cosR() + pos * 64 + f0), sn = *(const f32x4*)(p.sinR() + pos * 64 + f0);
-            f32x4 o0 = v0 * cs - v1 * sn, o1 = v1 * cs + v0 * sn;
-            if (blk < 4) {
-              *(s16x4*)(p.qr() + (unsigned)g * 512 + head * 128 + f0) = pack4(o0);
-              *(s16x4*)(p.qr() + (unsigned)g * 512 + head * 128 + 64 + f0) = pack4(o1);
-            } else {
-              o0 *= 0.08838834764831845f; o1 *= 0.08838834764831845f;
-              *(s16x4*)(p.kr() + (unsigned)g * 512 + head * 128 + f0) = pack4(o0);
-              *(s16x4*)(p.kr() + (unsigned)g * 512 + head * 128 + 64 + f0) = pack4(o1);
-              const float dec = exp2f((float)(63 - (rr & 63)) * l2g);
-#pragma unroll
-              for (int j = 0; j < 4; ++j) {
-                tl[(4 * fq + j) * 64 + rr] = f2bf(o0[j] * dec);
-                tl[(16 + 4 * fq + j) * 64 + rr] = f2bf(o1[j] * dec);
-              }
-            }
-          }
-          if (blk >= 4) {
-#pragma unroll
-            for (int i = 0; i < 4; ++i) {
-              const int id = lane + 64 * i, cp = id >> 3, tg = id & 7;
-              const bf16x8 v = *(const bf16x8*)(tl + cp * 64 + tg * 8);
-              const int f = 64 * (cp >> 4) + 16 * wc + (cp & 15);
-              u16* dst = samp ? p.krT() + (unsigned)64 * 128 * 2048 + ((unsigned)(b * 4 + head) * 128 + f) * 64 + tg * 8
-                              : p.krT() + ((unsigned)(b * 4 + head) * 128 + f) * 2048 + tb + tg * 8;
-              *(bf16x8*)dst = v;
-            }
-          }
-        } else if (blk < 12 || blk == 21) {
-#pragma unroll
-          for (int m = 0; m < 4; ++m) {
-            __builtin_amdgcn_sched_barrier(0);
-            const int rr = 16 * m + fr, g = R0 + rr;
-#pragma unroll
-            for (int n = 0; n < 2; ++n) {
-              const f32x4 v = acc[ai][bj][m][n];
-              if (blk == 21) {
-                float* o = samp ? p.out + OUT_VS + (unsigned)(g - NPROMPT) * 128 + P0 + 16 * n : p.out + OUT_VP + (unsigned)g * 128 + P0 + 16 * n;
-                *(f32x4*)o = v;
-              }
-#pragma unroll
-              for (int j = 0; j < 4; ++j) tl[(16 * n + 4 * fq + j) * 64 + rr] = f2bf(v[j]);
-            }
-          }
-#pragma unroll
-          for (int i = 0; i < 4; ++i) {
-            const int id = lane + 64 * i, cp = id >> 3, tg = id & 7;
-            const bf16x8 v = *(const bf16x8*)(tl + cp * 64 + tg * 8);
-            const int f = 32 * wc + cp;
-            u16* dst;
-            if (blk < 12) {
-              const int head = blk & 3;
-              dst = samp ? p.vrT() + (unsigned)64 * 128 * 2048 + ((unsigned)(b * 4 + head) * 128 + f) * 64 + tg * 8
-                         : p.vrT() + ((unsigned)(b * 4 + head) * 128 + f) * 2048 + tb + tg * 8;
-            } else {
-              const int kvh = f >> 6, d = f & 63;
-              dst = samp ? p.vaTS() + ((unsigned)(b * 2 + kvh) * 64 + d) * 2112 + 2048 + tg * 8
-                         : p.vaTP() + ((unsigned)(b * 2 + kvh) * 64 + d) * 2048 + tb + tg * 8;
-            }
-            *(bf16x8*)dst = v;
-          }
-        } else if ((blk >= 12 && blk < 16) || (blk >= 22 && blk < 26)) {
-          const int colbase = (blk < 16) ? (blk - 12) * 128 : 512 + (blk - 22) * 128;
-#pragma unroll
-          for (int m = 0; m < 4; ++m) {
-            __builtin_amdgcn_sched_barrier(0);
-            const int g = R0 + 16 * m + fr;
-#pragma unroll
-            for (int n = 0; n < 2; ++n) {
-              f32x4 v = acc[ai][bj][m][n];
-              v[0] = siluf(v[0]); v[1] = siluf(v[1]); v[2] = siluf(v[2]); v[3] = siluf(v[3]);
-              *(s16x4*)(p.gate() + (unsigned)g * 1024 + colbase + P0 + 16 * n) = pack4(v);
-            }
-          }
-        } else {
-          const bool ropew = ((wc & 1) == 0) && !(blk == 30 && wc >= 2);
-#pragma unroll
-          for (int m = 0; m < 4; ++m) {
-            __builtin_amdgcn_sched_barrier(0);
-            const int rr = 16 * m + fr, g = R0 + rr, pos = posb + rr;
-            f32x4 v0 = acc[ai][bj][m][0];
-            const f32x4 v1 = acc[ai][bj][m][1];
-            if (ropew) {
-              f32x4 pr;
-              pr[0] = __shfl_xor(v0[0], 32); pr[1] = __shfl_xor(v0[1], 32); pr[2] = __shfl_xor(v0[2], 32); pr[3] = __shfl_xor(v0[3], 32);
-              const f32x4 cs = *(const f32x4*)(p.cosA() + pos * 8 + 4 * (fq & 1)), sn = *(const f32x4*)(p.sinA() + pos * 8 + 4 * (fq & 1));
-              v0 = (fq < 2) ? v0 * cs - pr * sn : v0 * cs + pr * sn;
-            }
-            if (blk < 20) {
-              const float sc = 0.125f * 1.4426950408889634f;
-              *(s16x4*)(p.qa() + (unsigned)g * 512 + (blk - 16) * 128 + P0) = pack4(v0 * sc);
-              *(s16x4*)(p.qa() + (unsigned)g * 512 + (blk - 16) * 128 + P0 + 16) = pack4(v1 * sc);
-            } else if (blk == 20) {
-              float* o = samp ? p.out + OUT_KS + (unsigned)(g - NPROMPT) * 128 + P0 : p.out + OUT_KP + (unsigned)g * 128 + P0;
-              *(f32x4*)o = v0; *(f32x4*)(o + 16) = v1;
-              const int kvh = wc >> 1, d = P0 & 63;
-              u16* dst = samp ? p.kaS() + ((unsigned)(b * 2 + kvh) * 2112 + 2048 + rr) * 64 + d
-                              : p.kaP() + ((unsigned)(b * 2 + kvh) * 2048 + tb + rr) * 64 + d;
-              *(s16x4*)dst = pack4(v0); *(s16x4*)(dst + 16) = pack4(v1);
-            } else if (blk < 30) {
-              *(s16x4*)(p.qi() + (unsigned)g * 512 + (blk - 26) * 128 + P0) = pack4(v0);
-              *(s16x4*)(p.qi() + (unsigned)g * 512 + (blk - 26) * 128 + P0 + 16) = pack4(v1);
-            } else {
-              if (wc < 2) {
-                float* o = samp ? p.out + OUT_KIS + (unsigned)(g - NPROMPT) * 64 + P0 : p.out + OUT_KIP + (unsigned)g * 64 + P0;
-                *(f32x4*)o = v0; *(f32x4*)(o + 16) = v1;
-                u16* dst = samp ? p.kiS() + ((unsigned)b * 2112 + 2048 + rr) * 64 + P0 : p.kiP() + ((unsigned)b * 2048 + tb + rr) * 64 + P0;
-                *(s16x4*)dst = pack4(v0); *(s16x4*)(dst + 16) = pack4(v1);
-              } else if (wc == 2 && fq < 2) {
-                *(f32x4*)(p.wi() + (unsigned)g * 8 + 4 * fq) = v0 * 0.044194173824159216f;
-              }
-            }
-          }
-        }
-      }
-    }
-  }
-};
-
 DI unsigned hx_w(int row, int c8) { return (unsigned)(row * 256 + ((c8 ^ ((row & 15) << 1)) << 3)); }
 DI unsigned hx_r(int row, int c16) { return (unsigned)(row * 256 + ((c16 ^ (row & 15)) << 4)); }
 #define EPI_BAR() asm volatile("s_waitcnt lgkmcnt(0)\n\ts_barrier" ::: "memory")
+
+
+struct Epi1 {
+  Params p; LAS unsigned char* hl0;
+  DI void load_tabs(f32x4 (&tc)[4], f32x4 (&ts)[4], int tclass, int R0, bool samp, int wc, int fr, int fq) const {
+    const float* cb = (tclass == 1) ? p.cosR() : p.cosA();
+    const float* sb = (tclass == 1) ? p.sinR() : p.sinA();
+    const int pitch = (tclass == 1) ? 64 : 8;
+    const int coff = (tclass == 1) ? (16 * wc + 4 * fq) : (4 * (fq & 1));
+#pragma unroll
+    for (int m = 0; m < 4; ++m) {
+      const int rowg = R0 + 16 * m + fr;
+      const int pos = samp ? 2048 + ((rowg - NPROMPT) & 63) : (rowg & 2047);
+      tc[m] = *(const f32x4*)(cb + pos * pitch + coff);
+      ts[m] = *(const f32x4*)(sb + pos * pitch + coff);
+    }
+  }
+  template <int AI, int BJ>
+  DI void compute(f32x4 (&acc)[2][2][4][2], const f32x4 (&tc)[4], const f32x4 (&ts)[4], int blk, int wc, int fq) const {
+    if (blk < 8) {
+#pragma unroll
+      for (int m = 0; m < 4; ++m) {
+        const f32x4 v0 = acc[AI][BJ][m][0], v1 = acc[AI][BJ][m][1];
+        f32x4 o0 = v0 * tc[m] - v1 * ts[m], o1 = v1 * tc[m] + v0 * ts[m];
+        if (blk >= 4) { o0 *= 0.08838834764831845f; o1 *= 0.08838834764831845f; }
+        acc[AI][BJ][m][0] = o0; acc[AI][BJ][m][1] = o1;
+      }
+    } else if ((blk >= 12 && blk < 16) || (blk >= 22 && blk < 26)) {
+#pragma unroll
+      for (int m = 0; m < 4; ++m)
+#pragma unroll
+        for (int n = 0; n < 2; ++n) {
+          f32x4 v = acc[AI][BJ][m][n];
+          v[0] = siluf(v[0]); v[1] = siluf(v[1]); v[2] = siluf(v[2]); v[3] = siluf(v[3]);
+          acc[AI][BJ][m][n] = v;
+        }
+    } else if ((blk >= 8 && blk < 12) || blk == 21 || blk == 31) {
+    } else {
+      const bool ropew = ((wc & 1) == 0) && !(blk == 30 && wc >= 2);
+      if (ropew) {
+#pragma unroll
+        for (int m = 0; m < 4; ++m) {
+          const f32x4 v0 = acc[AI][BJ][m][0];
+          f32x4 pr;
+          pr[0] = __shfl_xor(v0[0], 32); pr[1] = __shfl_xor(v0[1], 32); pr[2] = __shfl_xor(v0[2], 32); pr[3] = __shfl_xor(v0[3], 32);
+          acc[AI][BJ][m][0] = (fq < 2) ? v0 * tc[m] - pr * ts[m] : v0 * tc[m] + pr * ts[m];
+        }
+      }
+      if (blk < 20) {
+        const float sc = 0.125f * 1.4426950408889634f;
+#pragma unroll
+        for (int m = 0; m < 4; ++m) { acc[AI][BJ][m][0] *= sc; acc[AI][BJ][m][1] *= sc; }
+      }
+    }
+  }
+  template <int AI, int BJ>
+  DI void emit(f32x4 (&acc)[2][2][4][2], const pg8::Unit& u, int blk, bool samp, int wr, int wc, int fr, int fq) const {
+    if (blk == 31) return;
+    LAS unsigned char* hl = hl0 + wr * 16384;
+    asm volatile("" : "+v"(fr), "+v"(fq));
+    const int lane = fr + 16 * fq;
+    const int P0 = 32 * wc + 4 * fq;
+    const int R0 = u.pm * 256 + AI * 128 + wr * 64;
+    int b, tb;
+    if (!samp) { b = R0 >> 11; tb = R0 & 2047; } else { b = (R0 - NPROMPT) >> 6; tb = 0; }
+    const bool retk = blk < 8;
+    const bool hasT = (blk >= 4 && blk < 12) || blk == 21;
+    const bool hasN = !(blk >= 8 && blk < 12) && blk != 21;
+    if (blk == 20 || blk == 21) {
+      float* ob = samp ? p.out + (blk == 20 ? OUT_KS : OUT_VS) + (unsigned)(R0 - NPROMPT) * 128u : p.out + (blk == 20 ? OUT_KP : OUT_VP) + (unsigned)R0 * 128u;
+#pragma unroll
+      for (int m = 0; m < 4; ++m) {
+        float* o2 = ob + (unsigned)(16 * m + fr) * 128u + P0;
+        *(f32x4*)o2 = acc[AI][BJ][m][0]; *(f32x4*)(o2 + 16) = acc[AI][BJ][m][1];
+      }
+    } else if (blk == 30) {
+      float* ob = samp ? p.out + OUT_KIS + (unsigned)(R0 - NPROMPT) * 64u : p.out + OUT_KIP + (unsigned)R0 * 64u;
+      float* wb = p.wi() + (unsigned)R0 * 8u;
+#pragma unroll
+      for (int m = 0; m < 4; ++m) {
+        if (wc < 2) {
+          float* o2 = ob + (unsigned)(16 * m + fr) * 64u + P0;
+          *(f32x4*)o2 = acc[AI][BJ][m][0]; *(f32x4*)(o2 + 16) = acc[AI][BJ][m][1];
+        } else if (wc == 2 && fq < 2) {
+          *(f32x4*)(wb + (unsigned)(16 * m + fr) * 8u + 4 * fq) = acc[AI][BJ][m][0] * 0.044194173824159216f;
+        }
+      }
+    }
+    if (hasN) {
+#pragma unroll
+      for (int m = 0; m < 4; ++m)
+#pragma unroll
+        for (int n = 0; n < 2; ++n) {
+          const int c8 = retk ? (16 * n + 4 * wc + fq) : (8 * wc + 4 * n + fq);
+          *(LAS s16x4*)(hl + hx_w(16 * m + fr, c8)) = pack4(acc[AI][BJ][m][n]);
+        }
+      u16* nb; unsigned pitch = 512u, hstr = 0u, cm = 15u;
+      if (blk < 4) nb = p.qr() + (unsigned)R0 * 512u + (blk & 3) * 128;
+      else if (blk < 8) nb = p.kr() + (unsigned)R0 * 512u + (blk & 3) * 128;
+      else if (blk < 16) { nb = p.gate() + (unsigned)R0 * 1024u + (blk - 12) * 128; pitch = 1024u; }
+      else if (blk < 20) nb = p.qa() + (unsigned)R0 * 512u + (blk - 16) * 128;
+      else if (blk == 20) { nb = samp ? p.kaS() + ((unsigned)(b * 2) * 2112u + 2048u) * 64u : p.kaP() + ((unsigned)(b * 2) * 2048u + tb) * 64u; pitch = 64u; hstr = samp ? 2112u * 64u : 2048u * 64u; cm = 7u; }
+      else if (blk < 26) { nb = p.gate() + (unsigned)R0 * 1024u + 512 + (blk - 22) * 128; pitch = 1024u; }
+      else if (blk < 30) nb = p.qi() + (unsigned)R0 * 512u + (blk - 26) * 128;
+      else { nb = samp ? p.kiS() + ((unsigned)b * 2112u + 2048u) * 64u : p.kiP() + ((unsigned)b * 2048u + tb) * 64u; pitch = 64u; cm = 7u; }
+      EPI_BAR();
+      const unsigned c16 = lane & 15;
+      const unsigned loff = (c16 >> 3) * hstr + (c16 & cm) * 8u;
+#pragma unroll
+      for (int i = 0; i < 4; ++i) {
+        const int row = 16 * wc + 4 * i + (lane >> 4);
+        const bf16x8 v = *(const LAS bf16x8*)(hl + hx_r(row, c16));
+        if (blk != 30 || c16 < 8) *(bf16x8*)(nb + (unsigned)row * pitch + loff) = v;
+      }
+      EPI_BAR();
+    }
+    if (hasT) {
+      const float l2g = log2gamma(blk & 3);
+#pragma unroll
+      for (int m = 0; m < 4; ++m) {
+        const int tok = 16 * m + fr;
+        const float dec = (blk < 8) ? exp2f((float)(63 - tok) * l2g) : 1.f;
+#pragma unroll
+        for (int n = 0; n < 2; ++n) {
+          const int fb = retk ? (64 * n + 16 * wc + 4 * fq) : (32 * wc + 16 * n + 4 * fq);
+#pragma unroll
+          for (int j = 0; j < 4; ++j) {
+            const int f = fb + j;
+            *(LAS u16*)(hl + f * 128 + ((((tok >> 3) ^ (f >> 2)) & 7) << 4) + (tok & 7) * 2) = f2bf(acc[AI][BJ][m][n][j] * dec);
+          }
+        }
+      }
+      u16* tbp; unsigned fstr;
+      if (blk < 12) {
+        u16* base = (blk < 8) ? p.krT() : p.vrT();
+        const unsigned bh = (unsigned)(b * 4 + (blk & 3)) * 128u;
+        tbp = samp ? base + 64u * 128u * 2048u + bh * 64u : base + bh * 2048u + tb;
+        fstr = samp ? 64u : 2048u;
+      } else {
+        tbp = samp ? p.vaTS() + (unsigned)b * 128u * 2112u + 2048u : p.vaTP() + (unsigned)b * 128u * 2048u + tb;
+        fstr = samp ? 2112u : 2048u;
+      }
+      EPI_BAR();
+#pragma unroll
+      for (int i = 0; i < 4; ++i) {
+        const int f = 32 * wc + 8 * i + (lane >> 3), ch = lane & 7;
+        const bf16x8 v = *(const LAS bf16x8*)(hl + f * 128 + (((ch ^ (f >> 2)) & 7) << 4));
+        *(bf16x8*)(tbp + (unsigned)f * fstr + ch * 8) = v;
+      }
+      EPI_BAR();
+    }
+  }
+  DI void operator()(f32x4 (&acc)[2][2][4][2], const pg8::Unit& u, int wr, int wc, int fr, int fq, int re) const {
+    const bool samp = (u.pm * 256 >= NPROMPT);
+    const int tclass = (u.pn < 4) ? 1 : ((u.pn == 8 || u.pn == 9 || u.pn == 10 || u.pn >= 13) ? 2 : 0);
+    const int blk0 = u.pn * 2, blk1 = u.pn * 2 + 1;
+    float rvv[2][4];
+#pragma unroll
+    for (int ai = 0; ai < 2; ++ai)
+#pragma unroll
+      for (int m = 0; m < 4; ++m) rvv[ai][m] = (1.f / REPK) * p.rinv()[u.pm * 256 + ai * 128 + wr * 64 + 16 * m + fr];
+    f32x4 tc[4], ts[4];
+    load_tabs(tc, ts, tclass, u.pm * 256 + wr * 64, samp, wc, fr, fq);
+#pragma unroll
+    for (int ai = 0; ai < 2; ++ai)
+#pragma unroll
+      for (int m = 0; m < 4; ++m)
+#pragma unroll
+        for (int bj = 0; bj < 2; ++bj)
+#pragma unroll
+          for (int n = 0; n < 2; ++n) acc[ai][bj][m][n] *= rvv[ai][m];
+    compute<0, 0>(acc, tc, ts, blk0, wc, fq);
+    compute<0, 1>(acc, tc, ts, blk1, wc, fq);
+    load_tabs(tc, ts, tclass, u.pm * 256 + 128 + wr * 64, samp, wc, fr, fq);
+    compute<1, 0>(acc, tc, ts, blk0, wc, fq);
+    compute<1, 1>(acc, tc, ts, blk1, wc, fq);
+    emit<0, 0>(acc, u, blk0, samp, wr, wc, fr, fq);
+    emit<0, 1>(acc, u, blk1, samp, wr, wc, fr, fq);
+    emit<1, 0>(acc, u, blk0, samp, wr, wc, fr, fq);
+    emit<1, 1>(acc, u, blk1, samp, wr, wc, fr, fq);
+  }
+};
 
 struct Epi2 {
   Params p; unsigned char* hl;
@@ -666,12 +692,10 @@
     for (int base = 0; base < nj; base += 4) {
 #pragma unroll
       for (int i = 0; i < 4; ++i) {
-        const int t = base + 4 + i;
-        if (t < nj) {
-          const int kt = w + 4 * t;
-          N0[i] = ldg8(ki + (size_t)(kt * 16 + qn) * 64 + quad * 8);
-          N1[i] = ldg8(ki + (size_t)(kt * 16 + qn) * 64 + 32 + quad * 8);
-        }
+        const int t = min(base + 4 + i, nj - 1);
+        const int kt = w + 4 * t;
+        N0[i] = ldg8(ki + (size_t)(kt * 16 + qn) * 64 + quad * 8);
+        N1[i] = ldg8(ki + (size_t)(kt * 16 + qn) * 64 + 32 + quad * 8);
       }
 #pragma unroll
       for (int i = 0; i < 4; ++i) {
@@ -721,12 +745,15 @@
     const int h = bh & 3;
     const float cd = exp2f(64.f * log2gamma(h));
     f32x4 s = {0.f, 0.f, 0.f, 0.f};
-    for (int c = 0; c < 32; ++c) {
-      const size_t base = (size_t)(bh * 32 + c) * 16384 + idx;
-      s16x4 o = pack4(s);
-      *(s16x4*)(p.sprevT() + base) = o;
-      f32x4 kv = *(const f32x4*)(p.kvT() + base);
-      s = s * cd + kv;
+    for (int c0 = 0; c0 < 32; c0 += 8) {
+      f32x4 kvb[8];
+#pragma unroll
+      for (int i = 0; i < 8; ++i) kvb[i] = *(const f32x4*)(p.kvT() + (size_t)(bh * 32 + c0 + i) * 16384 + idx);
+#pragma unroll
+      for (int i = 0; i < 8; ++i) {
+        *(s16x4*)(p.sprevT() + (size_t)(bh * 32 + c0 + i) * 16384 + idx) = pack4(s);
+        s = s * cd + kvb[i];
+      }
     }
     const int e = idx >> 7, d = idx & 127;
     float* o = p.out + OUT_STP + (size_t)bh * 16384;
@@ -856,16 +883,20 @@
     const float inv = 1.f / lt;
     const u16* grow = p.gate() + (size_t)(g0 + r) * 1024 + 512 + head * 64;
     u16* mrow = p.mix() + (size_t)(g0 + r) * 1024 + 512 + head * 64;
+    s16x4 gvv[2][4];
+#pragma unroll
+    for (int dt = 0; dt < 2; ++dt)
+#pragma unroll
+      for (int q4 = 0; q4 < 4; ++q4) gvv[dt][q4] = *(const s16x4*)(grow + dt * 32 + 8 * q4 + 4 * hh);
 #pragma unroll
     for (int dt = 0; dt < 2; ++dt)
 #pragma unroll
       for (int q4 = 0; q4 < 4; ++q4) {
         const int d = dt * 32 + 8 * q4 + 4 * hh;
-        s16x4 gv = *(const s16x4*)(grow + d);
         f32x4 of;
 #pragma unroll
         for (int j = 0; j < 4; ++j) {
-          const float gf = __uint_as_float(((unsigned)(u16)gv[j]) << 16);
+          const float gf = __uint_as_float(((unsigned)(u16)gvv[dt][q4][j]) << 16);
           of[j] = O[dt][q4 * 4 + j] * inv * gf;
         }
         *(s16x4*)(mrow + d) = pack4(of);
@@ -938,18 +969,26 @@
   const float rinv = rsqrtf(tsum * (1.f / 128.f) + 1e-6f);
   const u16* grow = p.gate() + (size_t)(g0 + n) * 1024 + h * 128;
   u16* mrow = p.mix() + (size_t)(g0 + n) * 1024 + h * 128;
+  s16x4 gvv[2][4];
+  f32x4 ggv[2][4];
 #pragma unroll
   for (int et = 0; et < 2; ++et)
 #pragma unroll
     for (int q4 = 0; q4 < 4; ++q4) {
       const int e = (2 * eh + et) * 32 + 8 * q4 + 4 * hh;
-      s16x4 gv = *(const s16x4*)(grow + e);
-      f32x4 gg = *(const f32x4*)(p.ret_gn_g + h * 128 + e);
+      gvv[et][q4] = *(const s16x4*)(grow + e);
+      ggv[et][q4] = *(const f32x4*)(p.ret_gn_g + h * 128 + e);
+    }
+#pragma unroll
+  for (int et = 0; et < 2; ++et)
+#pragma unroll
+    for (int q4 = 0; q4 < 4; ++q4) {
+      const int e = (2 * eh + et) * 32 + 8 * q4 + 4 * hh;
       f32x4 of;
 #pragma unroll
       for (int j = 0; j < 4; ++j) {
-        const float gf = __uint_as_float(((unsigned)(u16)gv[j]) << 16);
-        of[j] = tot[et][q4 * 4 + j] * rinv * gg[j] * gf;
+        const float gf = __uint_as_float(((unsigned)(u16)gvv[et][q4][j]) << 16);
+        of[j] = tot[et][q4 * 4 + j] * rinv * ggv[et][q4][j] * gf;
       }
       *(s16x4*)(mrow + e) = pack4(of);
     }
@@ -1011,22 +1050,23 @@
 __global__ void __launch_bounds__(512, 2) fwd_megakernel(Params p) {
   __shared__ __attribute__((aligned(16))) unsigned char lds[LDS_BYTES];
   cg::grid_group grid = cg::this_grid();
-#define FRESH_TID() int tid = threadIdx.x; asm volatile("" : "+v"(tid)); const int half = tid >> 8, htid = tid & 255; unsigned char* ldsh = lds + half * HALF_LDS; (void)htid; (void)ldsh;
+  const int wave_id = __builtin_amdgcn_readfirstlane((int)threadIdx.x >> 6);
+#define FRESH_TID() int tid = wave_id * 64 + lane_id(); asm volatile("" : "+v"(tid)); const int half = tid >> 8, htid = tid & 255; unsigned char* ldsh = lds + half * HALF_LDS; (void)htid; (void)ldsh;
   if (p.out == nullptr) grid.sync();
-  if (threadIdx.x == 0) (void)xb_add(&p.bar()[XB_XCNT(xb_xcc_id())], 1u);
+  if (wave_id == 0 && lane_id() == 0) (void)xb_add(&p.bar()[XB_XCNT(xb_xcc_id())], 1u);
   for (int rep = 0; rep < REP0; ++rep) {
   { FRESH_TID(); phase_prep(p, tid); }
-  xcd_barrier(p.bar());
+  xcd_barrier(p.bar(), wave_id);
   }
   for (int rep = 0; rep < REP1; ++rep) {
   {
     FRESH_TID();
     pg8::Gemm g; g.A = p.xb(); g.Bt = p.WtIn(); g.M = NTOK; g.N = 4096; g.K = 1024;
     pg8::StaticOrder S; S.init(g.M, g.N, (int)gridDim.x, (int)blockIdx.x); S.permtab = 0xEFBCD87694105A32ull;
-    Epi1 E; E.p = p; E.tl = (u16*)(lds + pg8::STAGE_BYTES + (tid >> 6) * 4096);
-    pg8::gemm_phase<Epi1>((LAS unsigned char*)lds, g, S, E);
-  }
-  xcd_barrier(p.bar());
+    Epi1 E; E.p = p; E.hl0 = (LAS unsigned char*)lds + pg8::STAGE_BYTES;
+    pg8::gemm_phase<Epi1>((LAS unsigned char*)lds, g, S, E, wave_id);
+  }
+  xcd_barrier(p.bar(), wave_id);
   }
   for (int rep = 0; rep < REP2; ++rep) {
   {
@@ -1044,7 +1084,7 @@
       } else { for (int rkv = 0; rkv < REPKV; ++rkv) ret_kv_item(p, it - 2080, ht); }
     }
   }
-  xcd_barrier(p.bar());
+  xcd_barrier(p.bar(), wave_id);
   }
   for (int rep = 0; rep < REP3; ++rep) {
   {
@@ -1067,7 +1107,7 @@
       } else scan_item(p, it - 1056, ht);
     }
   }
-  xcd_barrier(p.bar());
+  xcd_barrier(p.bar(), wave_id);
   }
   for (int rep = 0; rep < REP4; ++rep) {
   {
@@ -1091,17 +1131,16 @@
       }
     }
   }
-  xcd_barrier(p.bar());
+  xcd_barrier(p.bar(), wave_id);
   }
   for (int rep = 0; rep < REP5; ++rep) {
   {
     pg8::Gemm g; g.A = p.mix(); g.Bt = p.WtOut(); g.M = NTOK; g.N = 1024; g.K = 1024;
     pg8::StaticOrder S; S.init(g.M, g.N, (int)gridDim.x, (int)blockIdx.x);
-    int tid2 = threadIdx.x; asm volatile("" : "+v"(tid2));
-    Epi2 E; E.p = p; E.hl = lds + pg8::STAGE_BYTES + (tid2 >> 8) * 16384;
-    pg8::gemm_phase<Epi2>((LAS unsigned char*)lds, g, S, E);
-  }
-  xcd_barrier(p.bar());
+    Epi2 E; E.p = p; E.hl = lds + pg8::STAGE_BYTES + (wave_id >> 2) * 16384;
+    pg8::gemm_phase<Epi2>((LAS unsigned char*)lds, g, S, E, wave_id);
+  }
+  xcd_barrier(p.bar(), wave_id);
   }
   { FRESH_TID(); phase_final(p, tid); }
 }
```

Measured after the change: 1.150 ms. 1.05x faster.
